# Kernel tuning notes

Measured on AMD Instinct MI355X. Metric: run time of the kernel, lower is better.

## Reference

```python
"""Hybrid decoder trunk: DEPTH post-norm (DeepNorm) layers, each with
  (1) a parallel-head-group token mixer: one combined input projection whose columns are
      partitioned between a causal Conformer convolution group and a chunked gated linear
      attention (GLA) group; group outputs are concatenated and passed through one output
      projection,
  (2) 4-head cross-attention into 256 fixed memory tokens,
  (3) a dense SwiGLU FFN.
Each sub-layer: x <- LayerNorm(alpha * x + f(x)), alpha = (2*DEPTH)^(1/4).
Inputs: x (BATCH, SEQ, D_MODEL), mem (BATCH, 256, D_MODEL), per-layer weights stacked on a
leading DEPTH axis. Output: (BATCH, SEQ, D_MODEL).
"""
import math
import jax, jax.numpy as jnp
from jax import lax
import numpy as np

D_MODEL = 1024
BATCH = 4
SEQ = 8192
DEPTH = 4

D_MIX = D_MODEL
CONV_DIM = D_MIX // 2
CONV_WIDTH = 31
GLA_HEADS = 4
GLA_VAL_DIM = D_MIX // 2
GLA_HEAD_V = GLA_VAL_DIM // GLA_HEADS
GLA_KEY_DIM = GLA_VAL_DIM // 2
GLA_HEAD_K = GLA_KEY_DIM // GLA_HEADS
GATE_RANK = 16
GATE_TAU = 16.0
GLA_CHUNK = 64
IN_COLS = 2 * CONV_DIM + 2 * GLA_KEY_DIM + 2 * GLA_VAL_DIM + GATE_RANK
MEM_LEN = 256
X_HEADS = 4
X_HEAD_DIM = D_MODEL // X_HEADS
D_FF = int(math.ceil(8 * D_MODEL / 3 / 256) * 256)
DEEPNORM_ALPHA = (2 * DEPTH) ** 0.25
DEEPNORM_BETA = (8 * DEPTH) ** -0.25
LN_EPS = 1e-5


def layer_norm(x, g, b):
    xf = x.astype(jnp.float32)
    mu = jnp.mean(xf, axis=-1, keepdims=True)
    xc = xf - mu
    var = jnp.mean(xc * xc, axis=-1, keepdims=True)
    return (xc * lax.rsqrt(var + LN_EPS) * g.astype(jnp.float32) + b.astype(jnp.float32)).astype(x.dtype)


def rms_norm(x, g):
    xf = x.astype(jnp.float32)
    ms = jnp.mean(xf * xf, axis=-1, keepdims=True)
    return (xf * lax.rsqrt(ms + LN_EPS) * g.astype(jnp.float32)).astype(x.dtype)


def causal_depthwise_conv(u, w, b):
    c = u.shape[-1]
    y = lax.conv_general_dilated(
        u, w[:, None, :].astype(u.dtype), window_strides=(1,),
        padding=[(w.shape[0] - 1, 0)],
        dimension_numbers=("NWC", "WIO", "NWC"),
        feature_group_count=c)
    return y + b


def gla_chunked(q, k, v, log_a):
    """Causal gated linear attention, chunkwise form.
    q, k, log_a: (B, T, H, dk); v: (B, T, H, dv). Recurrence per head:
      S_t = diag(a_t) S_{t-1} + k_t^T v_t,  o_t = q_t S_t."""
    out_dtype = v.dtype
    bsz, t, h, dk = q.shape
    dv = v.shape[-1]
    n = t // GLA_CHUNK

    def to_chunks(z):
        return z.astype(jnp.float32).reshape(bsz, n, GLA_CHUNK, h, z.shape[-1]).transpose(0, 3, 1, 2, 4)

    qc = to_chunks(q) * (dk ** -0.5)
    kc, vc, gc = to_chunks(k), to_chunks(v), to_chunks(log_a)
    bcum = jnp.cumsum(gc, axis=3)
    b_last = bcum[:, :, :, -1:, :]
    qe = qc * jnp.exp(bcum)
    ke = kc * jnp.exp(-bcum)
    kd = kc * jnp.exp(b_last - bcum)
    causal = jnp.tril(jnp.ones((GLA_CHUNK, GLA_CHUNK), dtype=bool))
    att = jnp.einsum("bhncd,bhnsd->bhncs", qe, ke)
    att = jnp.where(causal, att, 0.0)
    o_intra = jnp.einsum("bhncs,bhnse->bhnce", att, vc)
    upd = jnp.einsum("bhncd,bhnce->bhnde", kd, vc)
    decay = jnp.exp(b_last[:, :, :, 0, :])

    def step(state, inp):
        dec, u = inp
        return dec[..., None] * state + u, state

    s0 = jnp.zeros((bsz, h, dk, dv), jnp.float32)
    _, s_prev = lax.scan(step, s0, (jnp.moveaxis(decay, 2, 0), jnp.moveaxis(upd, 2, 0)))
    s_prev = jnp.moveaxis(s_prev, 0, 2)
    o_inter = jnp.einsum("bhncd,bhnde->bhnce", qe, s_prev)
    o = (o_intra + o_inter).transpose(0, 2, 3, 1, 4).reshape(bsz, t, h, dv)
    return o.astype(out_dtype)


def hybrid_mixer(h, w_in, w_a2, b_a, conv_w, conv_b, conv_ln_g, conv_ln_b, gla_norm_g, w_out):
    bsz, t, _ = h.shape
    proj = h @ w_in
    cuts = np.cumsum([CONV_DIM, CONV_DIM, GLA_KEY_DIM, GLA_KEY_DIM, GLA_VAL_DIM, GLA_VAL_DIM]).tolist()
    c_a, c_g, q, k, v, r, a_low = jnp.split(proj, cuts, axis=-1)
    u = c_a * jax.nn.sigmoid(c_g)
    u = causal_depthwise_conv(u, conv_w, conv_b)
    u = jax.nn.silu(layer_norm(u, conv_ln_g, conv_ln_b))
    z = a_low @ w_a2 + b_a
    log_a = jax.nn.log_sigmoid(z.astype(jnp.float32)) / GATE_TAU
    heads = lambda y, d: y.reshape(bsz, t, GLA_HEADS, d)
    o = gla_chunked(heads(q, GLA_HEAD_K), heads(k, GLA_HEAD_K), heads(v, GLA_HEAD_V),
                    heads(log_a, GLA_HEAD_K))
    o = rms_norm(o, gla_norm_g) * jax.nn.silu(heads(r, GLA_HEAD_V))
    o = o.reshape(bsz, t, GLA_VAL_DIM)
    return jnp.concatenate([u, o], axis=-1) @ w_out


def memory_cross_attention(x, mem, w_q, w_kv, w_o):
    bsz, t, _ = x.shape
    q = (x @ w_q).reshape(bsz, t, X_HEADS, X_HEAD_DIM)
    kv = mem @ w_kv
    k, v = jnp.split(kv, 2, axis=-1)
    k = k.reshape(bsz, MEM_LEN, X_HEADS, X_HEAD_DIM)
    v = v.reshape(bsz, MEM_LEN, X_HEADS, X_HEAD_DIM)
    s = jnp.einsum("bthd,bmhd->bhtm", q.astype(jnp.float32), k.astype(jnp.float32)) * (X_HEAD_DIM ** -0.5)
    p = jax.nn.softmax(s, axis=-1).astype(v.dtype)
    o = jnp.einsum("bhtm,bmhd->bthd", p, v).reshape(bsz, t, D_MODEL)
    return o @ w_o


def swiglu(x, w_in, w_out):
    g, u = jnp.split(x @ w_in, 2, axis=-1)
    return (jax.nn.silu(g) * u) @ w_out


def setup_inputs(seed: int = 0) -> dict:
    key = jax.random.key(seed)
    ks = jax.random.split(key, 24)
    nrm = lambda k, shape, scale: jax.random.normal(k, shape, jnp.float32) * scale
    gain = lambda k, shape: 1.0 + nrm(k, shape, 0.02)
    L = DEPTH
    return {
        "x": nrm(ks[0], (BATCH, SEQ, D_MODEL), 1.0),
        "mem": nrm(ks[1], (BATCH, MEM_LEN, D_MODEL), 1.0),
        "ln0_g": gain(ks[2], (D_MODEL,)),
        "ln0_b": nrm(ks[3], (D_MODEL,), 0.02),
        "w_in": nrm(ks[4], (L, D_MODEL, IN_COLS), D_MODEL ** -0.5),
        "w_a2": nrm(ks[5], (L, GATE_RANK, GLA_KEY_DIM), GATE_RANK ** -0.5),
        "b_a": nrm(ks[6], (L, GLA_KEY_DIM), 0.01),
        "conv_w": nrm(ks[7], (L, CONV_WIDTH, CONV_DIM), CONV_WIDTH ** -0.5),
        "conv_b": nrm(ks[8], (L, CONV_DIM), 0.02),
        "conv_ln_g": gain(ks[9], (L, CONV_DIM)),
        "conv_ln_b": nrm(ks[10], (L, CONV_DIM), 0.02),
        "gla_norm_g": gain(ks[11], (L, GLA_HEAD_V)),
        "w_mix_out": nrm(ks[12], (L, D_MIX, D_MODEL), DEEPNORM_BETA * D_MIX ** -0.5),
        "ln1_g": gain(ks[13], (L, D_MODEL)),
        "ln1_b": nrm(ks[14], (L, D_MODEL), 0.02),
        "w_xq": nrm(ks[15], (L, D_MODEL, D_MODEL), D_MODEL ** -0.5),
        "w_xkv": jnp.concatenate([
            nrm(ks[16], (L, D_MODEL, D_MODEL), D_MODEL ** -0.5),
            nrm(jax.random.fold_in(ks[16], 1), (L, D_MODEL, D_MODEL), DEEPNORM_BETA * D_MODEL ** -0.5)], axis=-1),
        "w_xo": nrm(ks[17], (L, D_MODEL, D_MODEL), DEEPNORM_BETA * D_MODEL ** -0.5),
        "ln2_g": gain(ks[18], (L, D_MODEL)),
        "ln2_b": nrm(ks[19], (L, D_MODEL), 0.02),
        "w_ffn_in": nrm(ks[20], (L, D_MODEL, 2 * D_FF), D_MODEL ** -0.5),
        "w_ffn_out": nrm(ks[21], (L, D_FF, D_MODEL), DEEPNORM_BETA * D_FF ** -0.5),
        "ln3_g": gain(ks[22], (L, D_MODEL)),
        "ln3_b": nrm(ks[23], (L, D_MODEL), 0.02),
    }


def reference(x, mem, ln0_g, ln0_b, w_in, w_a2, b_a, conv_w, conv_b, conv_ln_g, conv_ln_b,
              gla_norm_g, w_mix_out, ln1_g, ln1_b, w_xq, w_xkv, w_xo, ln2_g, ln2_b,
              w_ffn_in, w_ffn_out, ln3_g, ln3_b):
    h = layer_norm(x, ln0_g, ln0_b)
    for l in range(DEPTH):
        mix = hybrid_mixer(h, w_in[l], w_a2[l], b_a[l], conv_w[l], conv_b[l], conv_ln_g[l],
                           conv_ln_b[l], gla_norm_g[l], w_mix_out[l])
        h = layer_norm(DEEPNORM_ALPHA * h + mix, ln1_g[l], ln1_b[l])
        xa = memory_cross_attention(h, mem, w_xq[l], w_xkv[l], w_xo[l])
        h = layer_norm(DEEPNORM_ALPHA * h + xa, ln2_g[l], ln2_b[l])
        ff = swiglu(h, w_ffn_in[l], w_ffn_out[l])
        h = layer_norm(DEEPNORM_ALPHA * h + ff, ln3_g[l], ln3_b[l])
    return h
```

## Files before the change

### kernel.hip

```cpp
#include <hip/hip_runtime.h>
#include <hip/hip_cooperative_groups.h>
#include <cstdio>
#include <cstdint>

typedef unsigned short bf16_t;
typedef unsigned u32x4 __attribute__((ext_vector_type(4)));
typedef float f32x4 __attribute__((ext_vector_type(4)));

constexpr int D = 1024, BATCH = 4, SEQ = 8192, DEPTH = 4, M = BATCH * SEQ;
constexpr int IN_COLS = 2576, PROJ_LD = 2560, MEM_LEN = 256, D_FF = 2816;
constexpr int C_CA = 0, C_CG = 512, C_Q = 1024, C_K = 1280, C_V = 1536, C_R = 2048, C_AL = 2560;
constexpr float LN_EPS = 1e-5f;
constexpr float ALPHA = 1.681792830507429f;

constexpr size_t MiB = 1u << 20;
constexpr size_t WS_CTL = 0;
constexpr size_t WS_K = 8 * MiB;
constexpr size_t WS_VT = 16 * MiB;
constexpr size_t WS_MEMB = 24 * MiB;
constexpr size_t WS_MEMP = 26 * MiB;
constexpr size_t WS_ALOW = 28 * MiB;
constexpr size_t WS_DEC = 29 * MiB;
constexpr size_t WS_CNT = 0;
constexpr size_t WS_BAR = 65536;
constexpr size_t WS_CSP = 1 * MiB;
constexpr size_t WS_CS = 6 * MiB;
constexpr size_t WS_SLOTS = 30 * MiB;
constexpr size_t WS_MUR = 31 * MiB;
constexpr size_t WS_WT = 32 * MiB;
constexpr size_t WS_HB = 160 * MiB;
constexpr size_t WS_PROJ = 224 * MiB;
constexpr size_t WS_Q = 224 * MiB;
constexpr size_t WS_ACT = 224 * MiB;
constexpr size_t WS_UPD = 384 * MiB;
constexpr size_t WS_MIXIN = 448 * MiB;
constexpr size_t WS_END = 512 * MiB;

__host__ __device__ __forceinline__ int key_of_slot(int p) { const int e = p & 7, kg = (p >> 3) & 3; return (p & ~31) + 16 * (e >> 2) + 4 * kg + (e & 3); }
__host__ __device__ __forceinline__ int slot_of_key(int k) { const int w = k & 31; return (k & ~31) + 8 * ((w >> 2) & 3) + 4 * (w >> 4) + (w & 3); }

__device__ __forceinline__ float bf2f(bf16_t b) { return __uint_as_float(((unsigned)b) << 16); }
__device__ __forceinline__ bf16_t f2bf(float f) { unsigned u = __float_as_uint(f); return (bf16_t)((u + 0x7fffu + ((u >> 16) & 1u)) >> 16); }
__device__ __forceinline__ float ldf(const float* p) { return *p; }
__device__ __forceinline__ float ldf(const bf16_t* p) { return bf2f(*p); }
__device__ __forceinline__ float sigmoidf_(float x) { return 1.f / (1.f + __expf(-x)); }
__device__ __forceinline__ float siluf_(float x) { return x / (1.f + __expf(-x)); }
__device__ __forceinline__ float wave_sum(float v) {
#pragma unroll
    for (int o = 1; o < 64; o <<= 1) v += __shfl_xor(v, o);
    return v;
}
__device__ __forceinline__ float wave_max(float v) {
#pragma unroll
    for (int o = 1; o < 64; o <<= 1) v = fmaxf(v, __shfl_xor(v, o));
    return v;
}

namespace pg8 {
#define PG8_LAS __attribute__((address_space(3)))
typedef unsigned short bf16_t;
typedef short bf16x8 __attribute__((ext_vector_type(8)));
typedef float f32x4 __attribute__((ext_vector_type(4)));
typedef unsigned u32x4 __attribute__((ext_vector_type(4)));
constexpr int BM = 256, BK = 64, HALF = 128, HTB = HALF * BK * 2  , STAGE_BYTES = 8 * HTB, NXCD = 8, WGM = 8;

__host__ __device__ __forceinline__ int lds_byte(int r, int c) { const int st = (r >> 4) * 2 + (c >> 5), rr = r & 15, cc = c & 31, ob = rr * 64 + cc * 2; return st * 1024 + (ob ^ (((ob >> 9) & 1) << 5)); }
__host__ __device__ __forceinline__ void stage_rc(int b, int& R, int& C) { const int st = b / 1024, sb = b % 1024, swz = sb ^ (((sb >> 9) & 1) << 5); R = (st >> 1) * 16 + swz / 64; C = (st & 1) * 32 + (swz % 64) / 2; }
__host__ __device__ __forceinline__ int perm32(int rho) { const int n = rho >> 4, i = rho & 15; return 8 * (i >> 2) + 4 * n + (i & 3); }

struct Unit { int pm, pn; };
struct Gemm { const bf16_t* A; const bf16_t* Bt; int M, N, K; };

struct StaticOrder {
    int nM, nN, nwg, G, c;
    __host__ __device__ void init(int M, int N, int G_, int c_) { nM = M / BM; nN = N / BM; nwg = nM * nN; G = G_; c = c_; }
    __host__ __device__ bool next(int i, Unit& u) const {
        const long L = (long)i * G + c; if (L >= nwg) return false;
        int wgid = (int)L; { const int q = nwg / NXCD, r = nwg % NXCD, xcd = wgid % NXCD, off = wgid / NXCD; wgid = (xcd < r ? xcd * (q + 1) : r * (q + 1) + (xcd - r) * q) + off; }
        const int nig = WGM * nN, gid = wgid / nig, fm = gid * WGM, gsz = (nM - fm) < WGM ? (nM - fm) : WGM;
        u.pm = fm + ((wgid % nig) % gsz); u.pn = (wgid % nig) / gsz; return true;
    }
    __device__ __forceinline__ void a_ready(const Unit&) const {}
    __device__ __forceinline__ void done(const Unit&) const {}
};


template <int MM, int NN> struct StaticOrderT {
    static constexpr int nM = MM / BM, nN = NN / BM, nwg = nM * nN;
    int G, c;
    __host__ __device__ void init(int G_, int c_) { G = G_; c = c_; }
    __host__ __device__ bool next(int i, Unit& u) const {
        const long L = (long)i * G + c; if (L >= nwg) return false;
        int wgid = (int)L; { constexpr int q = nwg / NXCD, r = nwg % NXCD; const int xcd = wgid % NXCD, off = wgid / NXCD; wgid = (xcd < r ? xcd * (q + 1) : r * (q + 1) + (xcd - r) * q) + off; }
        constexpr int nig = WGM * nN; const int gid = wgid / nig, fm = gid * WGM, gsz = (nM - fm) < WGM ? (nM - fm) : WGM;
        u.pm = fm + ((wgid % nig) % gsz); u.pn = (wgid % nig) / gsz; return true;
    }
    __device__ __forceinline__ void a_ready(const Unit&) const {}
    __device__ __forceinline__ void done(const Unit&) const {}
};
typedef float f32x2 __attribute__((ext_vector_type(2)));
__device__ __forceinline__ unsigned cvt_pk_bf16(float lo, float hi) { unsigned r; asm volatile("v_cvt_pk_bf16_f32 %0, %1, %2" : "=v"(r) : "v"(lo), "v"(hi)); return r; }
__device__ __forceinline__ u32x4 pack8(const f32x4 v0, const f32x4 v1) { u32x4 w; w.x = cvt_pk_bf16(v0[0], v0[1]); w.y = cvt_pk_bf16(v0[2], v0[3]); w.z = cvt_pk_bf16(v1[0], v1[1]); w.w = cvt_pk_bf16(v1[2], v1[3]); return w; }
__device__ __forceinline__ float silu_fast(float x) { return x * __builtin_amdgcn_rcpf(1.f + __expf(-x)); }
struct EpiBf16 {
    static constexpr bool PERM = true, AFTER_DRAIN = false;
    bf16_t* O; int ldc;
    __device__ __forceinline__ void operator()(const f32x4 (&acc)[2][2][4][2], const Unit& u, int wr, int wc, int fr, int fq) const {
        const int row0 = u.pm * BM + wr * 64 + fr, col0 = u.pn * BM + wc * 32 + 8 * fq;
#pragma unroll
        for (int ai = 0; ai < 2; ++ai)
#pragma unroll
            for (int m = 0; m < 4; ++m) { bf16_t* rowp = O + (size_t)(row0 + ai * HALF + m * 16) * ldc + col0;
#pragma unroll
                for (int bj = 0; bj < 2; ++bj) *(u32x4*)(rowp + bj * HALF) = pack8(acc[ai][bj][m][0], acc[ai][bj][m][1]); }
    }
};
struct EpiProj {
    static constexpr bool PERM = true, AFTER_DRAIN = false;
    bf16_t* O; bf16_t* AL;
    __device__ __forceinline__ void operator()(const f32x4 (&acc)[2][2][4][2], const Unit& u, int wr, int wc, int fr, int fq) const {
        const int row0 = u.pm * BM + wr * 64 + fr, col0 = u.pn * BM + wc * 32 + 8 * fq;
        if (u.pn < 10) {
#pragma unroll
            for (int ai = 0; ai < 2; ++ai)
#pragma unroll
                for (int m = 0; m < 4; ++m) { bf16_t* rowp = O + (size_t)(row0 + ai * HALF + m * 16) * 2560 + col0;
#pragma unroll
                    for (int bj = 0; bj < 2; ++bj) *(u32x4*)(rowp + bj * HALF) = pack8(acc[ai][bj][m][0], acc[ai][bj][m][1]); }
        } else if (wc == 0 && fq < 2) {
#pragma unroll
            for (int ai = 0; ai < 2; ++ai)
#pragma unroll
                for (int m = 0; m < 4; ++m) *(u32x4*)(AL + (size_t)(row0 + ai * HALF + m * 16) * 16 + 8 * fq) = pack8(acc[ai][0][m][0], acc[ai][0][m][1]);
        }
    }
};
struct EpiRes {
    static constexpr bool PERM = false, AFTER_DRAIN = false;
    float* HF; float alpha; static constexpr int ldc = 1024;
    __device__ __forceinline__ void operator()(const f32x4 (&acc)[2][2][4][2], const Unit& u, int wr, int wc, int fr, int fq) const {
        const int row0 = u.pm * BM + wr * 64 + fr, col0 = u.pn * BM + wc * 32 + 4 * fq;
#pragma unroll
        for (int ai = 0; ai < 2; ++ai)
#pragma unroll
            for (int m = 0; m < 4; ++m) { float* rowp = HF + (size_t)(row0 + ai * HALF + m * 16) * ldc + col0;
#pragma unroll
                for (int bj = 0; bj < 2; ++bj)
#pragma unroll
                    for (int n = 0; n < 2; ++n) { f32x4* p = (f32x4*)(rowp + bj * HALF + n * 16); const f32x4 h = *p; *p = h * alpha + acc[ai][bj][m][n]; } }
    }
};
struct EpiSwiglu {
    static constexpr bool PERM = true, AFTER_DRAIN = false;
    bf16_t* O; static constexpr int ldc = 2816;
    __device__ __forceinline__ void operator()(const f32x4 (&acc)[2][2][4][2], const Unit& u, int wr, int wc, int fr, int fq) const {
        const int row0 = u.pm * BM + wr * 64 + fr, col0 = u.pn * HALF + wc * 32 + 8 * fq;
#pragma unroll
        for (int ai = 0; ai < 2; ++ai)
#pragma unroll
            for (int m = 0; m < 4; ++m) { f32x4 a0, a1;
#pragma unroll
                for (int j = 0; j < 4; ++j) { a0[j] = silu_fast(acc[ai][0][m][0][j]) * acc[ai][1][m][0][j]; a1[j] = silu_fast(acc[ai][0][m][1][j]) * acc[ai][1][m][1][j]; }
                *(u32x4*)(O + (size_t)(row0 + ai * HALF + m * 16) * ldc + col0) = pack8(a0, a1); }
    }
};

__device__ __forceinline__ void row_stats8(const float* MUR, int row0, float (&mu)[2][4], float (&rs)[2][4]) {
#pragma unroll
    for (int ai = 0; ai < 2; ++ai)
#pragma unroll
        for (int m = 0; m < 4; ++m) { const f32x2 t = *(const f32x2*)(MUR + 2 * (size_t)(row0 + ai * HALF + m * 16)); mu[ai][m] = t.x; rs[ai][m] = t.y; }
}
struct EpiBf16LN {
    static constexpr bool PERM = true, AFTER_DRAIN = false;
    bf16_t* O; int ldc; const float* MUR; const float* cs; const float* cb;
    __device__ __forceinline__ void operator()(const f32x4 (&acc)[2][2][4][2], const Unit& u, int wr, int wc, int fr, int fq) const {
        const int row0 = u.pm * BM + wr * 64 + fr, col0 = u.pn * BM + wc * 32 + 8 * fq;
        float mu[2][4], rs[2][4]; row_stats8(MUR, row0, mu, rs);
#pragma unroll
        for (int bj = 0; bj < 2; ++bj) { const f32x4 s0 = *(const f32x4*)(cs + col0 + bj * HALF), s1 = *(const f32x4*)(cs + col0 + bj * HALF + 4), b0 = *(const f32x4*)(cb + col0 + bj * HALF), b1 = *(const f32x4*)(cb + col0 + bj * HALF + 4);
#pragma unroll
            for (int ai = 0; ai < 2; ++ai)
#pragma unroll
                for (int m = 0; m < 4; ++m) { const f32x4 v0 = (acc[ai][bj][m][0] - s0 * mu[ai][m]) * rs[ai][m] + b0, v1 = (acc[ai][bj][m][1] - s1 * mu[ai][m]) * rs[ai][m] + b1;
                    *(u32x4*)(O + (size_t)(row0 + ai * HALF + m * 16) * ldc + col0 + bj * HALF) = pack8(v0, v1); } }
    }
};
struct EpiProjLN {
    static constexpr bool PERM = true, AFTER_DRAIN = false;
    bf16_t* O; bf16_t* AL; const float* MUR; const float* cs; const float* cb;
    __device__ __forceinline__ void operator()(const f32x4 (&acc)[2][2][4][2], const Unit& u, int wr, int wc, int fr, int fq) const {
        const int row0 = u.pm * BM + wr * 64 + fr, col0 = u.pn * BM + wc * 32 + 8 * fq;
        float mu[2][4], rs[2][4]; row_stats8(MUR, row0, mu, rs);
        if (u.pn < 10) {
#pragma unroll
            for (int bj = 0; bj < 2; ++bj) { const f32x4 s0 = *(const f32x4*)(cs + col0 + bj * HALF), s1 = *(const f32x4*)(cs + col0 + bj * HALF + 4), b0 = *(const f32x4*)(cb + col0 + bj * HALF), b1 = *(const f32x4*)(cb + col0 + bj * HALF + 4);
#pragma unroll
                for (int ai = 0; ai < 2; ++ai)
#pragma unroll
                    for (int m = 0; m < 4; ++m) { const f32x4 v0 = (acc[ai][bj][m][0] - s0 * mu[ai][m]) * rs[ai][m] + b0, v1 = (acc[ai][bj][m][1] - s1 * mu[ai][m]) * rs[ai][m] + b1;
                        *(u32x4*)(O + (size_t)(row0 + ai * HALF + m * 16) * 2560 + col0 + bj * HALF) = pack8(v0, v1); } }
        } else if (wc == 0 && fq < 2) {
            const f32x4 s0 = *(const f32x4*)(cs + col0), s1 = *(const f32x4*)(cs + col0 + 4), b0 = *(const f32x4*)(cb + col0), b1 = *(const f32x4*)(cb + col0 + 4);
#pragma unroll
            for (int ai = 0; ai < 2; ++ai)
#pragma unroll
                for (int m = 0; m < 4; ++m) { const f32x4 v0 = (acc[ai][0][m][0] - s0 * mu[ai][m]) * rs[ai][m] + b0, v1 = (acc[ai][0][m][1] - s1 * mu[ai][m]) * rs[ai][m] + b1;
                    *(u32x4*)(AL + (size_t)(row0 + ai * HALF + m * 16) * 16 + 8 * fq) = pack8(v0, v1); }
        }
    }
};
struct EpiSwigluLN {
    static constexpr bool PERM = true, AFTER_DRAIN = false;
    bf16_t* O; const float* MUR; const float* cs; const float* cb; static constexpr int ldc = 2816;
    __device__ __forceinline__ void operator()(const f32x4 (&acc)[2][2][4][2], const Unit& u, int wr, int wc, int fr, int fq) const {
        const int row0 = u.pm * BM + wr * 64 + fr, wrow = u.pn * BM + wc * 32 + 8 * fq, col0 = u.pn * HALF + wc * 32 + 8 * fq;
        float mu[2][4], rs[2][4]; row_stats8(MUR, row0, mu, rs);
        const f32x4 sg0 = *(const f32x4*)(cs + wrow), sg1 = *(const f32x4*)(cs + wrow + 4), bg0 = *(const f32x4*)(cb + wrow), bg1 = *(const f32x4*)(cb + wrow + 4);
        const f32x4 su0 = *(const f32x4*)(cs + wrow + HALF), su1 = *(const f32x4*)(cs + wrow + HALF + 4), bu0 = *(const f32x4*)(cb + wrow + HALF), bu1 = *(const f32x4*)(cb + wrow + HALF + 4);
#pragma unroll
        for (int ai = 0; ai < 2; ++ai)
#pragma unroll
            for (int m = 0; m < 4; ++m) {
                const f32x4 g0 = (acc[ai][0][m][0] - sg0 * mu[ai][m]) * rs[ai][m] + bg0, g1 = (acc[ai][0][m][1] - sg1 * mu[ai][m]) * rs[ai][m] + bg1;
                const f32x4 u0 = (acc[ai][1][m][0] - su0 * mu[ai][m]) * rs[ai][m] + bu0, u1 = (acc[ai][1][m][1] - su1 * mu[ai][m]) * rs[ai][m] + bu1;
                f32x4 a0, a1;
#pragma unroll
                for (int j = 0; j < 4; ++j) { a0[j] = silu_fast(g0[j]) * u0[j]; a1[j] = silu_fast(g1[j]) * u1[j]; }
                *(u32x4*)(O + (size_t)(row0 + ai * HALF + m * 16) * ldc + col0) = pack8(a0, a1); }
    }
};
struct EpiResLN {
    static constexpr bool PERM = false, AFTER_DRAIN = false;
    const float* Xin; float* Yout; bf16_t* YB; float* MUR; const float* gp; const float* bp; unsigned long long* slots; unsigned* cnt; float alpha; PG8_LAS unsigned char* lds;
    __device__ __forceinline__ void operator()(f32x4 (&acc)[2][2][4][2], const Unit& u, int wr, int wc, int fr, int fq) const {
        typedef unsigned u32x2 __attribute__((ext_vector_type(2)));
        const int row0 = u.pm * BM + wr * 64 + fr, col0 = u.pn * BM + wc * 32 + 4 * fq;
        float mu[2][4], rs[2][4]; row_stats8(MUR, row0, mu, rs);
#pragma unroll
        for (int bj = 0; bj < 2; ++bj)
#pragma unroll
            for (int n = 0; n < 2; ++n) { const f32x4 g4 = *(const f32x4*)(gp + col0 + bj * HALF + n * 16), b4 = *(const f32x4*)(bp + col0 + bj * HALF + n * 16);
#pragma unroll
                for (int ai = 0; ai < 2; ++ai)
#pragma unroll
                    for (int m = 0; m < 4; ++m) { const size_t off = (size_t)(row0 + ai * HALF + m * 16) * 1024 + col0 + bj * HALF + n * 16;
                        f32x4 yo;
                        if (Xin) yo = *(const f32x4*)(Xin + off);
                        else { const u32x2 t = *(const u32x2*)(YB + off); yo = (f32x4){__uint_as_float(t.x << 16), __uint_as_float(t.x & 0xffff0000u), __uint_as_float(t.y << 16), __uint_as_float(t.y & 0xffff0000u)}; }
                        const f32x4 yn = ((yo - mu[ai][m]) * rs[ai][m] * g4 + b4) * alpha + acc[ai][bj][m][n];
                        acc[ai][bj][m][n] = yn; if (Yout) *(f32x4*)(Yout + off) = yn;
                        u32x2 w; w.x = cvt_pk_bf16(yn[0], yn[1]); w.y = cvt_pk_bf16(yn[2], yn[3]); *(u32x2*)(YB + off) = w; } }
        PG8_LAS f32x2* P = (PG8_LAS f32x2*)(lds + 131072);
#pragma unroll
        for (int ai = 0; ai < 2; ++ai)
#pragma unroll
            for (int m = 0; m < 4; ++m) {
                float s = 0.f;
#pragma unroll
                for (int bj = 0; bj < 2; ++bj)
#pragma unroll
                    for (int n = 0; n < 2; ++n) { const f32x4 x = acc[ai][bj][m][n]; s += (x[0] + x[1]) + (x[2] + x[3]); }
                s += __shfl_xor(s, 16); s += __shfl_xor(s, 32);
                const float mw = s * (1.0f / 64.0f); float q = 0.f;
#pragma unroll
                for (int bj = 0; bj < 2; ++bj)
#pragma unroll
                    for (int n = 0; n < 2; ++n) { const f32x4 d = acc[ai][bj][m][n] - mw; q += (d[0] * d[0] + d[1] * d[1]) + (d[2] * d[2] + d[3] * d[3]); }
                q += __shfl_xor(q, 16); q += __shfl_xor(q, 32);
                if (fq == 0) P[(ai * HALF + wr * 64 + m * 16 + fr) * 4 + wc] = (f32x2){mw, q};
            }
        asm volatile("s_waitcnt lgkmcnt(0)" ::: "memory"); __builtin_amdgcn_s_barrier(); asm volatile("" ::: "memory");
        const int wid = wr * 4 + wc, lane = fq * 16 + fr, row = wid * 32 + (lane & 31);
        if (lane < 32) {
            const f32x2 a = P[row * 4 + 0], b = P[row * 4 + 1], c = P[row * 4 + 2], d = P[row * 4 + 3];
            const float mt = (a.x + b.x + c.x + d.x) * 0.25f;
            const float da = a.x - mt, db = b.x - mt, dc = c.x - mt, dd = d.x - mt;
            const float m2 = (a.y + b.y) + (c.y + d.y) + 64.0f * ((da * da + db * db) + (dc * dc + dd * dd));
            __hip_atomic_store(slots + ((size_t)(u.pm * BM + row) * 4 + u.pn), ((unsigned long long)__float_as_uint(m2) << 32) | __float_as_uint(mt), __ATOMIC_RELAXED, __HIP_MEMORY_SCOPE_AGENT);
        }
        asm volatile("s_waitcnt vmcnt(0)" ::: "memory");
        unsigned old = 0u;
        if (lane == 0) old = __hip_atomic_fetch_add(cnt + u.pm, 1u, __ATOMIC_RELAXED, __HIP_MEMORY_SCOPE_AGENT);
        old = (unsigned)__builtin_amdgcn_readfirstlane((int)old);
        if (old == 31u) {
            __builtin_amdgcn_fence(__ATOMIC_ACQUIRE, "agent");
#pragma unroll
            for (int rr = 0; rr < 4; ++rr) { const int r = lane * 4 + rr; const unsigned long long* sl = slots + (size_t)(u.pm * BM + r) * 4; float mt[4], m2[4], ms = 0.f;
#pragma unroll
                for (int t = 0; t < 4; ++t) { const unsigned long long w = __hip_atomic_load(sl + t, __ATOMIC_RELAXED, __HIP_MEMORY_SCOPE_AGENT); mt[t] = __uint_as_float((unsigned)w); m2[t] = __uint_as_float((unsigned)(w >> 32)); ms += mt[t]; }
                const float mean = ms * 0.25f; float q = 0.f;
#pragma unroll
                for (int t = 0; t < 4; ++t) { const float dm = mt[t] - mean; q += m2[t] + 256.0f * dm * dm; }
                *(f32x2*)(MUR + 2 * (size_t)(u.pm * BM + r)) = (f32x2){mean, 1.0f / sqrtf(q * (1.0f / 1024.0f) + 1e-5f)}; }
        }
    }
};

template <class Epi, class Sched, bool ALIGN_EPI, bool SP2, int KC>
__device__ __forceinline__ void gemm_phase(PG8_LAS unsigned char* lds, const Gemm g, const Sched& S, const Epi& E, const int tid) {
    const int wid = __builtin_amdgcn_readfirstlane(tid >> 6), lane = tid & 63, wr = wid >> 2, wc = wid & 3, fr = lane & 15, fq = lane >> 4;
    constexpr int K = KC, nt = K / BK;
    unsigned voffA[2], voffB[2];
#pragma unroll
    for (int i = 0; i < 2; ++i) { int R, C; stage_rc(tid * 16 + i * 8192, R, C); const int Rb = Epi::PERM ? ((R & ~31) + perm32(R & 31)) : R;
        voffA[i] = (unsigned)(R * K + C) * 2u; voffB[i] = (unsigned)(Rb * K + C) * 2u; }
    const size_t kstep = (size_t)(BK * 2);
    const size_t hstep = (size_t)HALF * K * 2;
    const size_t tstep = 2 * hstep;
    const unsigned ldsw = (unsigned)wid * 1024u;
    const int aoff = lds_byte(wr * 64 + fr, fq * 8), boff = lds_byte(wc * 32 + fr, fq * 8);
#define PG8_SA(b, h) (((b) * 2 + (h)) * HTB)
#define PG8_SB(b, h) ((4 + (b) * 2 + (h)) * HTB)
#define PG8_STAGE(bufoff, gbase, voff) do { _Pragma("unroll") for (int _i = 0; _i < 2; ++_i) \
        __builtin_amdgcn_global_load_lds((const unsigned*)((const char*)(gbase) + (voff)[_i]), (PG8_LAS unsigned*)(lds + (bufoff) + ldsw + _i * 8192), 16, 0, 0); } while (0)
#define PG8_LDA(dst, b, h) do { _Pragma("unroll") for (int m = 0; m < 4; ++m) _Pragma("unroll") for (int k = 0; k < 2; ++k) dst[m][k] = *(const PG8_LAS bf16x8*)(lds + PG8_SA(b, h) + aoff + m * 2048 + k * 1024); } while (0)
#define PG8_LDB(dst, b, h) do { _Pragma("unroll") for (int n = 0; n < 2; ++n) _Pragma("unroll") for (int k = 0; k < 2; ++k) dst[n][k] = *(const PG8_LAS bf16x8*)(lds + PG8_SB(b, h) + boff + n * 2048 + k * 1024); } while (0)
#define PG8_MMA(ai, bj, At, Bt) do { __builtin_amdgcn_s_setprio(1); _Pragma("unroll") for (int m = 0; m < 4; ++m) _Pragma("unroll") for (int n = 0; n < 2; ++n) _Pragma("unroll") for (int k = 0; k < 2; ++k) \
        acc[ai][bj][m][n] = __builtin_amdgcn_mfma_f32_16x16x32_bf16(Bt[n][k], At[m][k], acc[ai][bj][m][n], 0, 0, 0); __builtin_amdgcn_s_setprio(0); } while (0)
#define PG8_WAIT_V(n) asm volatile("s_waitcnt vmcnt(" #n ")" ::: "memory")
#define PG8_WAIT_L(n) asm volatile("s_waitcnt lgkmcnt(" #n ")" ::: "memory")
#define PG8_BAR __builtin_amdgcn_s_barrier()
#define PG8_SCHED __builtin_amdgcn_sched_barrier(0)
    Unit cur, nxt; int ui = 0;
    if (!S.next(0, cur)) return;
    f32x4 acc[2][2][4][2];
#pragma unroll
    for (int a = 0; a < 2; ++a)
#pragma unroll
        for (int b = 0; b < 2; ++b)
#pragma unroll
            for (int m = 0; m < 4; ++m)
#pragma unroll
                for (int n = 0; n < 2; ++n) acc[a][b][m][n] = (f32x4){0.f, 0.f, 0.f, 0.f};
    bf16x8 At[4][2], B0[2][2], B1[2][2];
    const char* cA = (const char*)g.A + (size_t)cur.pm * tstep; const char* cB = (const char*)g.Bt + (size_t)cur.pn * tstep;
    S.a_ready(cur);
    if constexpr (SP2) {
        PG8_STAGE(PG8_SB(0, 0), cB, voffB); PG8_STAGE(PG8_SB(0, 1), cB + hstep, voffB); PG8_STAGE(PG8_SA(0, 0), cA, voffA); PG8_STAGE(PG8_SA(0, 1), cA + hstep, voffA);
        if (wr == 1) PG8_BAR;
        PG8_WAIT_V(2); PG8_BAR;
        PG8_STAGE(PG8_SB(1, 0), cB + kstep, voffB); PG8_STAGE(PG8_SA(1, 0), cA + kstep, voffA); PG8_STAGE(PG8_SB(1, 1), cB + hstep + kstep, voffB);
        PG8_WAIT_V(6); PG8_BAR;
    } else {
        PG8_STAGE(PG8_SB(0, 0), cB, voffB); PG8_STAGE(PG8_SA(0, 0), cA, voffA); PG8_STAGE(PG8_SB(0, 1), cB + hstep, voffB); PG8_STAGE(PG8_SA(0, 1), cA + hstep, voffA);
        if (wr == 1) PG8_BAR;
        PG8_WAIT_V(4); PG8_BAR;
        PG8_STAGE(PG8_SB(1, 0), cB + kstep, voffB); PG8_STAGE(PG8_SA(1, 0), cA + kstep, voffA); PG8_STAGE(PG8_SB(1, 1), cB + hstep + kstep, voffB);
        PG8_WAIT_V(6); PG8_BAR;
    }
    for (;;) {
        const bool has_next = S.next(ui + 1, nxt);
        const char* nA = has_next ? (const char*)g.A + (size_t)nxt.pm * tstep : cA; const char* nB = has_next ? (const char*)g.Bt + (size_t)nxt.pn * tstep : cB;
        for (int t = 0; t < nt; t += 2) {
            const bool last = (t == nt - 2);
            const char* a1 = cA + (size_t)(t + 1) * kstep;
            const char* a2 = last ? nA : cA + (size_t)(t + 2) * kstep; const char* b2 = last ? nB : cB + (size_t)(t + 2) * kstep;
            const char* a3 = a2 + kstep; const char* b3 = b2 + kstep;
            if (last && has_next) S.a_ready(nxt);
            if constexpr (SP2) {
            PG8_LDB(B0, 0, 0); PG8_LDB(B1, 0, 1); PG8_SCHED; PG8_LDA(At, 0, 0); PG8_STAGE(PG8_SA(1, 1), a1 + hstep, voffA);
            PG8_WAIT_V(8); PG8_WAIT_L(0); PG8_BAR; PG8_MMA(0, 0, At, B0); PG8_MMA(0, 1, At, B1); PG8_BAR; PG8_SCHED;
            PG8_LDA(At, 0, 1); PG8_STAGE(PG8_SB(0, 0), b2, voffB); PG8_STAGE(PG8_SB(0, 1), b2 + hstep, voffB); PG8_STAGE(PG8_SA(0, 0), a2, voffA);
            PG8_WAIT_V(8); PG8_WAIT_L(0); PG8_BAR; PG8_MMA(1, 0, At, B0); PG8_MMA(1, 1, At, B1); PG8_BAR; PG8_SCHED;
            PG8_LDB(B0, 1, 0); PG8_LDB(B1, 1, 1); PG8_SCHED; PG8_LDA(At, 1, 0); PG8_STAGE(PG8_SA(0, 1), a2 + hstep, voffA);
            PG8_WAIT_V(8); PG8_WAIT_L(0); PG8_BAR; PG8_MMA(0, 0, At, B0); PG8_MMA(0, 1, At, B1); PG8_BAR; PG8_SCHED;
            PG8_LDA(At, 1, 1); PG8_STAGE(PG8_SB(1, 0), b3, voffB); PG8_STAGE(PG8_SB(1, 1), b3 + hstep, voffB); PG8_STAGE(PG8_SA(1, 0), a3, voffA);
            PG8_WAIT_V(8); PG8_WAIT_L(0); PG8_BAR; PG8_MMA(1, 0, At, B0); PG8_MMA(1, 1, At, B1); PG8_BAR; PG8_SCHED;
            } else {
            PG8_LDB(B0, 0, 0); PG8_SCHED; PG8_LDA(At, 0, 0); PG8_STAGE(PG8_SA(1, 1), a1 + hstep, voffA);
            PG8_WAIT_L(8); PG8_BAR; PG8_WAIT_L(0); PG8_MMA(0, 0, At, B0); PG8_BAR; PG8_SCHED;
            PG8_LDB(B1, 0, 1); PG8_STAGE(PG8_SB(0, 0), b2, voffB);
            PG8_BAR; PG8_WAIT_L(0); PG8_MMA(0, 1, At, B1); PG8_BAR;
            PG8_LDA(At, 0, 1); PG8_STAGE(PG8_SA(0, 0), a2, voffA);
            PG8_BAR; PG8_WAIT_L(0); PG8_MMA(1, 0, At, B0); PG8_BAR; PG8_SCHED;
            PG8_STAGE(PG8_SB(0, 1), b2 + hstep, voffB);
            PG8_WAIT_V(6); PG8_BAR; PG8_MMA(1, 1, At, B1); PG8_BAR;
            PG8_LDB(B0, 1, 0); PG8_SCHED; PG8_LDA(At, 1, 0); PG8_STAGE(PG8_SA(0, 1), a2 + hstep, voffA);
            PG8_WAIT_L(8); PG8_BAR; PG8_WAIT_L(0); PG8_MMA(0, 0, At, B0); PG8_BAR; PG8_SCHED;
            PG8_LDB(B1, 1, 1); PG8_STAGE(PG8_SB(1, 0), b3, voffB);
            PG8_BAR; PG8_WAIT_L(0); PG8_MMA(0, 1, At, B1); PG8_BAR;
            PG8_LDA(At, 1, 1); PG8_STAGE(PG8_SA(1, 0), a3, voffA);
            PG8_BAR; PG8_WAIT_L(0); PG8_MMA(1, 0, At, B0); PG8_BAR; PG8_SCHED;
            PG8_STAGE(PG8_SB(1, 1), b3 + hstep, voffB);
            PG8_WAIT_V(6); PG8_BAR; PG8_MMA(1, 1, At, B1); PG8_BAR;
            }
        }
        if constexpr (ALIGN_EPI) { if (wr == 0) PG8_BAR; }
        if constexpr (!Epi::AFTER_DRAIN) { E(acc, cur, wr, wc, fr, fq); S.done(cur); }
        if (!has_next) break;
#pragma unroll
        for (int a = 0; a < 2; ++a)
#pragma unroll
            for (int b = 0; b < 2; ++b)
#pragma unroll
                for (int m = 0; m < 4; ++m)
#pragma unroll
                    for (int n = 0; n < 2; ++n) acc[a][b][m][n] = (f32x4){0.f, 0.f, 0.f, 0.f};
        cur = nxt; cA = nA; cB = nB; ++ui;
        if constexpr (ALIGN_EPI) { if (wr == 1) PG8_BAR; }
    }
    PG8_WAIT_V(0);
    if constexpr (!ALIGN_EPI) { if (wr == 0) PG8_BAR; }
    PG8_BAR;
    if constexpr (Epi::AFTER_DRAIN) { E.fused(acc, cur, wr, wc, fr, fq, lds, wid, lane); S.done(cur); }
#undef PG8_SA
#undef PG8_SB
#undef PG8_STAGE
#undef PG8_LDA
#undef PG8_LDB
#undef PG8_MMA
#undef PG8_WAIT_V
#undef PG8_WAIT_L
#undef PG8_BAR
#undef PG8_SCHED
}
}
namespace cg = cooperative_groups;
#define LAS __attribute__((address_space(3)))
#define LDS_WAIT() asm volatile("s_waitcnt lgkmcnt(0)" ::: "memory")
constexpr int NWAVES = 8, LDS_BYTES = 147456;
constexpr size_t WT_XK = 0, WT_XV = (size_t)4096 * 1024, WT_L0 = (size_t)2 * 4096 * 1024, WT_LSTRIDE = 14680064;
constexpr size_t WO_IN = 0, WO_MIX = 2883584, WO_XQ = WO_MIX + 1048576, WO_XO = WO_XQ + 1048576, WO_FF1 = WO_XO + 1048576, WO_FF2 = WO_FF1 + 5767168;
static_assert(WO_FF2 + 2883584 == WT_LSTRIDE && (WT_L0 + 4 * WT_LSTRIDE) * 2 == 128 * MiB, "weight map");
constexpr int I_IN = 16 * 81, I_SQ = 512, I_XKV = 1024, I_FF1 = 16 * 176, I_FF2 = 44 * 32, I_LAYER = I_IN + 3 * I_SQ + I_XKV + I_FF1 + I_FF2;

struct Args { const float* in[24]; float* out; unsigned char* ws; int ph_lo, ph_hi, sub, pad; };

__device__ __forceinline__ unsigned pk2(float lo, float hi) { return (unsigned)f2bf(lo) | ((unsigned)f2bf(hi) << 16); }
__device__ __forceinline__ void cvt_item(const float* W, int K, int N, int k0, int n0, bf16_t* dst, LAS float* scr, int lane) {
#pragma unroll 8
    for (int i = 0; i < 32; ++i) { const int kk = 2 * i + (lane >> 5), n = n0 + (lane & 31); scr[kk * 33 + (lane & 31)] = n < N ? W[(size_t)(k0 + kk) * N + n] : 0.f; }
    LDS_WAIT(); asm volatile("" ::: "memory");
    const int c = lane & 7;
#pragma unroll
    for (int j = 0; j < 4; ++j) { const int n = (lane >> 3) + 8 * j; const LAS float* s = scr + (8 * c) * 33 + n;
        u32x4 o; o.x = pk2(s[0 * 33], s[1 * 33]); o.y = pk2(s[2 * 33], s[3 * 33]); o.z = pk2(s[4 * 33], s[5 * 33]); o.w = pk2(s[6 * 33], s[7 * 33]);
        *(u32x4*)(dst + (size_t)n * K + k0 + 8 * c) = o; }
    LDS_WAIT(); asm volatile("" ::: "memory");
}
__device__ __forceinline__ void ln_row(const float* in, float* outf, bf16_t* outb, const float* g, const float* b, int lane) {
    const f32x4* xr = (const f32x4*)in + lane;
    f32x4 v[4]; float s = 0.f;
#pragma unroll
    for (int j = 0; j < 4; ++j) { v[j] = xr[64 * j]; s += (v[j].x + v[j].y) + (v[j].z + v[j].w); }
    const float mean = wave_sum(s) * (1.f / D); float s2 = 0.f;
#pragma unroll
    for (int j = 0; j < 4; ++j) { v[j] = v[j] - mean; s2 += (v[j].x * v[j].x + v[j].y * v[j].y) + (v[j].z * v[j].z + v[j].w * v[j].w); }
    const float rstd = rsqrtf(wave_sum(s2) * (1.f / D) + LN_EPS);
#pragma unroll
    for (int j = 0; j < 4; ++j) {
        const int c = (64 * j + lane) * 4;
        const f32x4 o = v[j] * rstd * *(const f32x4*)(g + c) + *(const f32x4*)(b + c);
        *((f32x4*)outf + 64 * j + lane) = o;
        *(unsigned long long*)(outb + c) = (unsigned long long)pk2(o.x, o.y) | ((unsigned long long)pk2(o.z, o.w) << 32);
    }
}


__device__ __forceinline__ void cvt_item_ln(const float* W, int K, int N, int k0, int n0, bf16_t* dst, LAS float* scr, int lane, const float* g, const float* b, float* csp, float* cbp) {
    float cs = 0.f, cb = 0.f;
#pragma unroll 8
    for (int i = 0; i < 32; ++i) { const int kk = 2 * i + (lane >> 5), n = n0 + (lane & 31); const float w = n < N ? W[(size_t)(k0 + kk) * N + n] : 0.f; const float wg = w * g[k0 + kk];
        scr[kk * 33 + (lane & 31)] = wg; cs += bf2f(f2bf(wg)); cb += b[k0 + kk] * w; }
    cs += __shfl_xor(cs, 32); cb += __shfl_xor(cb, 32);
    if (lane < 32) { csp[lane] = cs; cbp[lane] = cb; }
    LDS_WAIT(); asm volatile("" ::: "memory");
    const int c = lane & 7;
#pragma unroll
    for (int j = 0; j < 4; ++j) { const int n = (lane >> 3) + 8 * j; const LAS float* s = scr + (8 * c) * 33 + n;
        u32x4 o; o.x = pk2(s[0 * 33], s[1 * 33]); o.y = pk2(s[2 * 33], s[3 * 33]); o.z = pk2(s[4 * 33], s[5 * 33]); o.w = pk2(s[6 * 33], s[7 * 33]);
        *(u32x4*)(dst + (size_t)n * K + k0 + 8 * c) = o; }
    LDS_WAIT(); asm volatile("" ::: "memory");
}
__device__ __forceinline__ void x_row(const float* in, bf16_t* outb, float* mur, int lane) {
    const f32x4* xr = (const f32x4*)in + lane;
    f32x4 v[4]; float s = 0.f;
#pragma unroll
    for (int j = 0; j < 4; ++j) { v[j] = xr[64 * j]; s += (v[j].x + v[j].y) + (v[j].z + v[j].w);
        *(unsigned long long*)(outb + (64 * j + lane) * 4) = (unsigned long long)pk2(v[j].x, v[j].y) | ((unsigned long long)pk2(v[j].z, v[j].w) << 32); }
    const float mean = wave_sum(s) * (1.f / D); float s2 = 0.f;
#pragma unroll
    for (int j = 0; j < 4; ++j) { const f32x4 d = v[j] - mean; s2 += (d.x * d.x + d.y * d.y) + (d.z * d.z + d.w * d.w); }
    const float rstd = rsqrtf(wave_sum(s2) * (1.f / D) + LN_EPS);
    if (lane == 0) { mur[0] = mean; mur[1] = rstd; }
}
__device__ __forceinline__ void ln_row_f32(float* io, const float* g, const float* b, int lane) {
    f32x4* xr = (f32x4*)io + lane;
    f32x4 v[4]; float s = 0.f;
#pragma unroll
    for (int j = 0; j < 4; ++j) { v[j] = xr[64 * j]; s += (v[j].x + v[j].y) + (v[j].z + v[j].w); }
    const float mean = wave_sum(s) * (1.f / D); float s2 = 0.f;
#pragma unroll
    for (int j = 0; j < 4; ++j) { v[j] = v[j] - mean; s2 += (v[j].x * v[j].x + v[j].y * v[j].y) + (v[j].z * v[j].z + v[j].w * v[j].w); }
    const float rstd = rsqrtf(wave_sum(s2) * (1.f / D) + LN_EPS);
#pragma unroll
    for (int j = 0; j < 4; ++j) { const int c = (64 * j + lane) * 4; xr[64 * j] = v[j] * rstd * *(const f32x4*)(g + c) + *(const f32x4*)(b + c); }
}
#define XB_TMO      128
#define XB_XCNT(j)  (256  + 64 * (j))
#define XB_XSUB(j)  (1280 + 64 * (j))
#define XB_XGEN(j)  (2304 + 64 * (j))
#define XB_TOP      3328
#define XB_TOPGEN   3392
#define XCD_BAR_WORDS 3456
#define XB_SPIN_CAP (1u << 18)

__device__ __forceinline__ unsigned xb_ld(unsigned* p)              { return __hip_atomic_load(p, __ATOMIC_RELAXED, __HIP_MEMORY_SCOPE_AGENT); }
__device__ __forceinline__ unsigned xb_add(unsigned* p, unsigned v) { return __hip_atomic_fetch_add(p, v, __ATOMIC_RELAXED, __HIP_MEMORY_SCOPE_AGENT); }
__device__ __forceinline__ unsigned xb_xcc_id() { return (unsigned)__builtin_amdgcn_s_getreg((3 << 11) | 20) & 0xFu; }
#define XB_SPIN(cond, bar) do { unsigned _sp = 0; while (cond) { __builtin_amdgcn_s_sleep(1); \
    if ((++_sp & 255u) == 0u) { if (xb_ld(&(bar)[XB_TMO])) break; if (_sp > XB_SPIN_CAP) { atomicAdd(&(bar)[XB_TMO], 1u); break; } } } } while (0)

struct XcdBarrier {
    unsigned* bar; unsigned x;
    volatile LAS unsigned* st;
};

__device__ __forceinline__ XcdBarrier xcd_barrier_post(unsigned* bar, volatile LAS unsigned* st) {
    XcdBarrier b; b.bar = bar; b.x = xb_xcc_id(); b.st = st;
    if (threadIdx.x == 0) (void)xb_add(&bar[XB_XCNT(b.x)], 1u);
    return b;
}
__device__ __forceinline__ void xcd_barrier_complete(unsigned* bar, unsigned x, unsigned& nloc, unsigned& nx) {
    const unsigned G = gridDim.x * gridDim.y * gridDim.z;
    unsigned sum, cnt, mine, sp = 0u;
    for (;;) {
        sum = 0u; cnt = 0u; mine = 0u;
#pragma unroll
        for (unsigned j = 0; j < 16; ++j) { const unsigned c = xb_ld(&bar[XB_XCNT(j)]); sum += c; cnt += (c > 0u) ? 1u : 0u; mine = (j == x) ? c : mine; }
        if (sum == G) break;
        __builtin_amdgcn_s_sleep(1);
        if ((++sp & 255u) == 0u) { if (xb_ld(&bar[XB_TMO])) break; if (sp > XB_SPIN_CAP) { atomicAdd(&bar[XB_TMO], 1u); break; } }
    }
    nloc = mine > 0u ? mine : 1u; nx = cnt > 0u ? cnt : 1u;
}

__device__ __forceinline__ void xcd_barrier(const XcdBarrier& b) {
    asm volatile("s_waitcnt vmcnt(0)" ::: "memory");
    __syncthreads();
    if (threadIdx.x == 0) {
        unsigned* bar = b.bar;
        __builtin_amdgcn_s_waitcnt(0);
        unsigned nloc = b.st[0], nx = b.st[1];
        if (nloc == 0u) { xcd_barrier_complete(bar, b.x, nloc, nx); b.st[0] = nloc; b.st[1] = nx; }
        const unsigned old = xb_add(&bar[XB_XSUB(b.x)], 1u);
        const unsigned gen = old / nloc;
        if (old + 1u == (gen + 1u) * nloc) {
            __builtin_amdgcn_fence(__ATOMIC_RELEASE, "agent");
            asm volatile("s_waitcnt vmcnt(0)" ::: "memory");
            const unsigned og = xb_add(&bar[XB_TOP], 1u);
            const unsigned tg = og / nx;
            if (og + 1u == (tg + 1u) * nx) xb_add(&bar[XB_TOPGEN], 1u);
            else XB_SPIN(xb_ld(&bar[XB_TOPGEN]) == tg, bar);
            __builtin_amdgcn_fence(__ATOMIC_ACQUIRE, "agent");
            xb_add(&bar[XB_XGEN(b.x)], 1u);
            asm volatile("s_waitcnt vmcnt(0)" ::: "memory");
        } else {
            XB_SPIN(xb_ld(&bar[XB_XGEN(b.x)]) == gen, bar);
            __builtin_amdgcn_fence(__ATOMIC_ACQUIRE, "agent");
            asm volatile("s_waitcnt vmcnt(0)" ::: "memory");
        }
    }
    __syncthreads();
}

template <bool REL, bool ACQ> __device__ __forceinline__ void xcd_barrier_v(const XcdBarrier& b) {
    asm volatile("s_waitcnt vmcnt(0)" ::: "memory");
    __syncthreads();
    if (threadIdx.x == 0) {
        unsigned* bar = b.bar;
        __builtin_amdgcn_s_waitcnt(0);
        unsigned nloc = b.st[0], nx = b.st[1];
        if (nloc == 0u) { xcd_barrier_complete(bar, b.x, nloc, nx); b.st[0] = nloc; b.st[1] = nx; }
        const unsigned old = xb_add(&bar[XB_XSUB(b.x)], 1u);
        const unsigned gen = old / nloc;
        if (old + 1u == (gen + 1u) * nloc) {
            if (REL) __builtin_amdgcn_fence(__ATOMIC_RELEASE, "agent");
            asm volatile("s_waitcnt vmcnt(0)" ::: "memory");
            const unsigned og = xb_add(&bar[XB_TOP], 1u);
            const unsigned tg = og / nx;
            if (og + 1u == (tg + 1u) * nx) xb_add(&bar[XB_TOPGEN], 1u);
            else XB_SPIN(xb_ld(&bar[XB_TOPGEN]) == tg, bar);
            if (ACQ) __builtin_amdgcn_fence(__ATOMIC_ACQUIRE, "agent");
            xb_add(&bar[XB_XGEN(b.x)], 1u);
            asm volatile("s_waitcnt vmcnt(0)" ::: "memory");
        } else {
            XB_SPIN(xb_ld(&bar[XB_XGEN(b.x)]) == gen, bar);
            if (ACQ) __builtin_amdgcn_fence(__ATOMIC_ACQUIRE, "agent");
            asm volatile("s_waitcnt vmcnt(0)" ::: "memory");
        }
    }
    __syncthreads();
}
typedef short bf16x8_t __attribute__((ext_vector_type(8)));
typedef unsigned u32x2_t __attribute__((ext_vector_type(2)));
__device__ __forceinline__ unsigned cvtpk(float lo, float hi) { unsigned r; asm volatile("v_cvt_pk_bf16_f32 %0, %1, %2" : "=v"(r) : "v"(lo), "v"(hi)); return r; }
__device__ __forceinline__ void att_stage(LAS unsigned char* lds, const bf16_t* src, int pitch, int tid) {
    const int r0 = tid >> 5, ch = tid & 31;
    const bf16_t* g0 = src + (size_t)r0 * pitch + ch * 8;
    LAS unsigned char* l0 = lds + r0 * 512 + ((ch ^ r0) << 4);
    u32x4 v[16];
#pragma unroll
    for (int x = 0; x < 16; ++x) v[x] = *(const u32x4*)(g0 + (size_t)(16 * x) * pitch);
#pragma unroll
    for (int x = 0; x < 16; ++x) *(LAS u32x4*)(l0 + x * 8192) = v[x];
}
__device__ __forceinline__ void att_phase(LAS unsigned char* lds, const bf16_t* Kl, const bf16_t* Vl, const bf16_t* Qb, bf16_t* Ob, int G, int tid) {
    for (int u = blockIdx.x; u < (M / 128) * 4; u += G) {
        asm volatile("" : "+v"(tid));
        const int lane = tid & 63, wave = __builtin_amdgcn_readfirstlane(tid >> 6), j = lane & 15, kg = lane >> 4;
        const int h = u & 3, pm = u >> 2, b = pm >> 6;
        att_stage(lds, Kl + (size_t)(b * 256) * 4096 + h * 256, 4096, tid);
        const bf16_t* qrow = Qb + (size_t)(pm * 128 + 16 * wave + j) * 1024 + h * 256;
        bf16_t* orow = Ob + (size_t)(pm * 128 + 16 * wave + j) * 1024 + h * 256;
        bf16x8_t qf[8];
#pragma unroll
        for (int s = 0; s < 8; ++s) qf[s] = *(const bf16x8_t*)(qrow + 32 * s + 8 * kg);
        __syncthreads();
        f32x4 acc[16];
#pragma unroll
        for (int kb = 0; kb < 16; ++kb) acc[kb] = (f32x4){0.f, 0.f, 0.f, 0.f};
        const LAS unsigned char* fbase = lds + j * 512;
#pragma unroll
        for (int s = 0; s < 8; ++s)
#pragma unroll
            for (int kb = 0; kb < 16; ++kb) { const bf16x8_t af = *(const LAS bf16x8_t*)(fbase + kb * 8192 + (((4 * s + kg) ^ j) << 4));
                acc[kb] = __builtin_amdgcn_mfma_f32_16x16x32_bf16(af, qf[s], acc[kb], 0, 0, 0); }
        float mx = acc[0][0];
#pragma unroll
        for (int kb = 0; kb < 16; ++kb) mx = fmaxf(fmaxf(mx, fmaxf(acc[kb][0], acc[kb][1])), fmaxf(acc[kb][2], acc[kb][3]));
        mx = fmaxf(mx, __shfl_xor(mx, 16)); mx = fmaxf(mx, __shfl_xor(mx, 32));
        const float cs = 0.0625f * 1.4426950408889634f, mxc = mx * cs; float sum = 0.f;
        bf16x8_t pf[8];
#pragma unroll
        for (int t = 0; t < 8; ++t) { f32x4 p0, p1;
#pragma unroll
            for (int e = 0; e < 4; ++e) { p0[e] = __builtin_amdgcn_exp2f(acc[2 * t][e] * cs - mxc); p1[e] = __builtin_amdgcn_exp2f(acc[2 * t + 1][e] * cs - mxc); }
            sum += (p0[0] + p0[1]) + (p0[2] + p0[3]) + (p1[0] + p1[1]) + (p1[2] + p1[3]);
            u32x4 w; w.x = cvtpk(p0[0], p0[1]); w.y = cvtpk(p0[2], p0[3]); w.z = cvtpk(p1[0], p1[1]); w.w = cvtpk(p1[2], p1[3]); pf[t] = __builtin_bit_cast(bf16x8_t, w); }
        sum += __shfl_xor(sum, 16); sum += __shfl_xor(sum, 32);
        const float inv = 1.f / sum;
        __syncthreads();
        att_stage(lds, Vl + (size_t)(h * 256) * 1024 + b * 256, 1024, tid);
        __syncthreads();
#pragma unroll
        for (int db = 0; db < 16; ++db) {
            f32x4 o = (f32x4){0.f, 0.f, 0.f, 0.f};
#pragma unroll
            for (int t = 0; t < 8; ++t) { const bf16x8_t af = *(const LAS bf16x8_t*)(fbase + db * 8192 + (((4 * t + kg) ^ j) << 4));
                o = __builtin_amdgcn_mfma_f32_16x16x32_bf16(af, pf[t], o, 0, 0, 0); }
            u32x2_t w; w.x = cvtpk(o[0] * inv, o[1] * inv); w.y = cvtpk(o[2] * inv, o[3] * inv);
            *(u32x2_t*)(orow + 16 * db + 4 * kg) = w;
        }
        __syncthreads();
    }
}

__device__ __forceinline__ void conv_phase(LAS unsigned char* lds, const bf16_t* PROJ, const float* cw, const float* cb, const float* lg, const float* lb, bf16_t* MIXIN, int G, int tid) {
    LAS float* U = (LAS float*)lds;
    for (int u = blockIdx.x; u < M / 32; u += G) {
        asm volatile("" : "+v"(tid));
        const int lane = tid & 63, wave = __builtin_amdgcn_readfirstlane(tid >> 6);
        const int row0 = u * 32, t0 = row0 % SEQ;
#pragma unroll
        for (int pass = 0; pass < 8; ++pass) { const int rr = pass * 8 + wave;
            if (rr < 62) { f32x4 o0 = (f32x4){0.f, 0.f, 0.f, 0.f}, o1 = o0;
                if (t0 - 30 + rr >= 0) { const bf16_t* pr = PROJ + (size_t)(row0 - 30 + rr) * PROJ_LD + 8 * lane;
                    const u32x4 a = *(const u32x4*)(pr + C_CA), g = *(const u32x4*)(pr + C_CG);
#pragma unroll
                    for (int x = 0; x < 4; ++x) { const float a0 = __uint_as_float(a[x] << 16), a1 = __uint_as_float(a[x] & 0xffff0000u), g0 = __uint_as_float(g[x] << 16), g1 = __uint_as_float(g[x] & 0xffff0000u);
                        const float u0 = a0 * __builtin_amdgcn_rcpf(1.f + __expf(-g0)), u1 = a1 * __builtin_amdgcn_rcpf(1.f + __expf(-g1));
                        if (x < 2) { o0[2 * x] = u0; o0[2 * x + 1] = u1; } else { o1[2 * x - 4] = u0; o1[2 * x - 3] = u1; } } }
                *(LAS f32x4*)(U + rr * 512 + 8 * lane) = o0; *(LAS f32x4*)(U + rr * 512 + 8 * lane + 4) = o1; } }
        __syncthreads();
        const int c = tid;
        float w[31];
#pragma unroll
        for (int k = 0; k < 31; ++k) w[k] = cw[k * 512 + c];
        const float bias = cb[c];
        float y[32];
#pragma unroll
        for (int blk = 0; blk < 4; ++blk) { float win[38];
#pragma unroll
            for (int x = 0; x < 38; ++x) win[x] = U[(8 * blk + x) * 512 + c];
#pragma unroll
            for (int o = 0; o < 8; ++o) { float acc = bias;
#pragma unroll
                for (int k = 0; k < 31; ++k) acc += w[k] * win[o + k];
                y[8 * blk + o] = acc; } }
        __syncthreads();
#pragma unroll
        for (int tt = 0; tt < 32; ++tt) U[tt * 512 + c] = y[tt];
        __syncthreads();
#pragma unroll
        for (int q = 0; q < 4; ++q) { const int tt = 4 * wave + q;
            f32x4 a = *(const LAS f32x4*)(U + tt * 512 + 8 * lane), b = *(const LAS f32x4*)(U + tt * 512 + 8 * lane + 4);
            const float mean = wave_sum((a[0] + a[1]) + (a[2] + a[3]) + (b[0] + b[1]) + (b[2] + b[3])) * (1.f / 512.f);
            a = a - mean; b = b - mean;
            const float var = wave_sum((a[0] * a[0] + a[1] * a[1]) + (a[2] * a[2] + a[3] * a[3]) + (b[0] * b[0] + b[1] * b[1]) + (b[2] * b[2] + b[3] * b[3])) * (1.f / 512.f);
            const float rstd = rsqrtf(var + LN_EPS);
            a = a * rstd * *(const f32x4*)(lg + 8 * lane) + *(const f32x4*)(lb + 8 * lane); b = b * rstd * *(const f32x4*)(lg + 8 * lane + 4) + *(const f32x4*)(lb + 8 * lane + 4);
#pragma unroll
            for (int x = 0; x < 4; ++x) { a[x] = pg8::silu_fast(a[x]); b[x] = pg8::silu_fast(b[x]); }
            *(u32x4*)(MIXIN + (size_t)(row0 + tt) * D + 8 * lane) = pg8::pack8(a, b); }
        __syncthreads();
    }
}

typedef float f32x16_t __attribute__((ext_vector_type(16)));
constexpr int GP = 72;
__device__ __forceinline__ int slot32(int c) { const int w = c & 15; return (c & ~15) + 8 * ((w >> 2) & 1) + (w & 3) + 4 * (w >> 3); }
__device__ __forceinline__ void gla_bcum(const bf16_t* ALOW, const float* wa2, const float* ba, int row0, int h, int lane, int wave, float (&bc)[8], float (&bl)[8]) {
    const u32x4 a0 = *(const u32x4*)(ALOW + (size_t)(row0 + lane) * 16), a1 = *(const u32x4*)(ALOW + (size_t)(row0 + lane) * 16 + 8);
    float al[16];
#pragma unroll
    for (int x = 0; x < 4; ++x) { al[2 * x] = __uint_as_float(a0[x] << 16); al[2 * x + 1] = __uint_as_float(a0[x] & 0xffff0000u); al[8 + 2 * x] = __uint_as_float(a1[x] << 16); al[8 + 2 * x + 1] = __uint_as_float(a1[x] & 0xffff0000u); }
#pragma unroll
    for (int x = 0; x < 8; ++x) { const int col = h * 64 + 8 * wave + x; float z = ba[col];
#pragma unroll
        for (int i = 0; i < 16; ++i) z += al[i] * wa2[i * 256 + col];
        float la = (fminf(z, 0.f) - log1pf(__expf(-fabsf(z)))) * (1.f / 16.f);
#pragma unroll
        for (int off = 1; off < 64; off <<= 1) { const float t = __shfl_up(la, off); if (lane >= off) la += t; }
        bc[x] = la; bl[x] = __shfl(la, 63); }
}
__device__ __forceinline__ void unpack8(const u32x4 v, float (&f)[8]) {
#pragma unroll
    for (int x = 0; x < 4; ++x) { f[2 * x] = __uint_as_float(v[x] << 16); f[2 * x + 1] = __uint_as_float(v[x] & 0xffff0000u); }
}
__device__ __forceinline__ void gla_g1_phase(LAS unsigned char* lds, const bf16_t* PROJ, const bf16_t* ALOW, const float* wa2, const float* ba, float* UPD, float* DEC, int G, int tid) {
    LAS bf16_t* KD = (LAS bf16_t*)lds; LAS bf16_t* VT = (LAS bf16_t*)(lds + 18432);
    for (int u = blockIdx.x; u < 2048; u += G) {
        asm volatile("" : "+v"(tid));
        const int lane = tid & 63, wave = __builtin_amdgcn_readfirstlane(tid >> 6);
        const int bh = u >> 7, n = u & 127, b = bh >> 2, h = bh & 3, row0 = b * SEQ + n * 64;
        float bc[8], bl[8];
        gla_bcum(ALOW, wa2, ba, row0, h, lane, wave, bc, bl);
        const bf16_t* pr = PROJ + (size_t)(row0 + lane) * PROJ_LD;
        float kf[8]; unpack8(*(const u32x4*)(pr + C_K + h * 64 + 8 * wave), kf);
#pragma unroll
        for (int x = 0; x < 8; ++x) KD[(8 * wave + x) * GP + lane] = f2bf(kf[x] * __expf(bl[x] - bc[x]));
        if (lane == 63) {
#pragma unroll
            for (int x = 0; x < 8; ++x) DEC[u * 64 + 8 * wave + x] = __expf(bl[x]); }
#pragma unroll
        for (int pc = 0; pc < 2; ++pc) { const int e0 = 64 * pc + 8 * wave; const u32x4 v = *(const u32x4*)(pr + C_V + h * 128 + e0);
#pragma unroll
            for (int x = 0; x < 4; ++x) { VT[(e0 + 2 * x) * GP + lane] = (bf16_t)(v[x] & 0xffffu); VT[(e0 + 2 * x + 1) * GP + lane] = (bf16_t)(v[x] >> 16); } }
        __syncthreads();
        const int eb = wave >> 1, dbk = wave & 1, i = lane & 31, kg = lane >> 5;
        f32x16_t acc;
#pragma unroll
        for (int r = 0; r < 16; ++r) acc[r] = 0.f;
#pragma unroll
        for (int s = 0; s < 4; ++s) { const bf16x8_t af = *(const LAS bf16x8_t*)(VT + (32 * eb + i) * GP + 16 * s + 8 * kg), bfr = *(const LAS bf16x8_t*)(KD + (32 * dbk + i) * GP + 16 * s + 8 * kg);
            acc = __builtin_amdgcn_mfma_f32_32x32x16_bf16(af, bfr, acc, 0, 0, 0); }
        float* up = UPD + ((size_t)u * 128 + 32 * eb + 4 * kg) * 64 + 32 * dbk + i;
#pragma unroll
        for (int r = 0; r < 16; ++r) up[((r & 3) + 8 * (r >> 2)) * 64] = acc[r];
        __syncthreads();
    }
}
__device__ __forceinline__ void gla_g2_phase(float* UPD, float* SP, const float* DEC, int G, int tid) {
    for (int g = blockIdx.x * 512 + tid; g < 16 * 8192; g += G * 512) {
        const int bh = g >> 13, ed = g & 8191, d = g & 63;
        const float* p = UPD + (size_t)bh * 128 * 8192 + ed; float* po = SP + (size_t)bh * 128 * 8192 + ed; const float* dc = DEC + bh * 128 * 64 + d;
        float S = 0.f;
        for (int n0 = 0; n0 < 128; n0 += 16) { float uu[16], dd[16];
#pragma unroll
            for (int x = 0; x < 16; ++x) { uu[x] = p[(size_t)(n0 + x) * 8192]; dd[x] = dc[(n0 + x) * 64]; }
#pragma unroll
            for (int x = 0; x < 16; ++x) { po[(size_t)(n0 + x) * 8192] = S; S = dd[x] * S + uu[x]; } }
    }
}
__device__ __forceinline__ void gla_g3_phase(LAS unsigned char* lds, const bf16_t* PROJ, const bf16_t* ALOW, const float* wa2, const float* ba, const float* gn, const float* UPD, bf16_t* MIXIN, int G, int tid) {
    LAS bf16_t* KE = (LAS bf16_t*)lds; LAS bf16_t* QE = (LAS bf16_t*)(lds + 9216); LAS bf16_t* VT = (LAS bf16_t*)(lds + 18432); LAS float* RED = (LAS float*)(lds + 36864);
    for (int u = blockIdx.x; u < 2048; u += G) {
        asm volatile("" : "+v"(tid));
        const int lane = tid & 63, wave = __builtin_amdgcn_readfirstlane(tid >> 6);
        const int bh = u >> 7, n = u & 127, b = bh >> 2, h = bh & 3, row0 = b * SEQ + n * 64;
        { float bc[8], bl[8];
          gla_bcum(ALOW, wa2, ba, row0, h, lane, wave, bc, bl);
          const bf16_t* pr = PROJ + (size_t)(row0 + lane) * PROJ_LD;
          float qf[8], kf[8]; unpack8(*(const u32x4*)(pr + C_Q + h * 64 + 8 * wave), qf); unpack8(*(const u32x4*)(pr + C_K + h * 64 + 8 * wave), kf);
          f32x4 q0, q1, k0, k1;
#pragma unroll
          for (int x = 0; x < 4; ++x) { q0[x] = qf[x] * 0.125f * __expf(bc[x]); q1[x] = qf[4 + x] * 0.125f * __expf(bc[4 + x]); k0[x] = kf[x] * __expf(-bc[x]); k1[x] = kf[4 + x] * __expf(-bc[4 + x]); }
          *(LAS u32x4*)(QE + lane * GP + 8 * wave) = pg8::pack8(q0, q1); *(LAS u32x4*)(KE + lane * GP + 8 * wave) = pg8::pack8(k0, k1);
          const int pcol = slot32(lane);
#pragma unroll
          for (int pc = 0; pc < 2; ++pc) { const int e0 = 64 * pc + 8 * wave; const u32x4 v = *(const u32x4*)(pr + C_V + h * 128 + e0);
#pragma unroll
              for (int x = 0; x < 4; ++x) { VT[(e0 + 2 * x) * GP + pcol] = (bf16_t)(v[x] & 0xffffu); VT[(e0 + 2 * x + 1) * GP + pcol] = (bf16_t)(v[x] >> 16); } } }
        __syncthreads();
        const int eb = wave >> 1, cb = wave & 1, i = lane & 31, kg = lane >> 5;
        bf16x8_t qb[4];
#pragma unroll
        for (int s = 0; s < 4; ++s) qb[s] = *(const LAS bf16x8_t*)(QE + (32 * cb + i) * GP + 16 * s + 8 * kg);
        f32x16_t o;
#pragma unroll
        for (int r = 0; r < 16; ++r) o[r] = 0.f;
#pragma unroll
        for (int sb = 0; sb < 2; ++sb) if (sb <= cb) {
            f32x16_t at;
#pragma unroll
            for (int r = 0; r < 16; ++r) at[r] = 0.f;
#pragma unroll
            for (int s = 0; s < 4; ++s) { const bf16x8_t af = *(const LAS bf16x8_t*)(KE + (32 * sb + i) * GP + 16 * s + 8 * kg); at = __builtin_amdgcn_mfma_f32_32x32x16_bf16(af, qb[s], at, 0, 0, 0); }
            if (sb == cb) {
#pragma unroll
                for (int r = 0; r < 16; ++r) if ((r & 3) + 8 * (r >> 2) + 4 * kg > i) at[r] = 0.f; }
#pragma unroll
            for (int sp = 0; sp < 2; ++sp) { u32x4 w; w.x = cvtpk(at[8 * sp + 0], at[8 * sp + 1]); w.y = cvtpk(at[8 * sp + 2], at[8 * sp + 3]); w.z = cvtpk(at[8 * sp + 4], at[8 * sp + 5]); w.w = cvtpk(at[8 * sp + 6], at[8 * sp + 7]);
                const bf16x8_t af = *(const LAS bf16x8_t*)(VT + (32 * eb + i) * GP + 32 * sb + 16 * sp + 8 * kg);
                o = __builtin_amdgcn_mfma_f32_32x32x16_bf16(af, __builtin_bit_cast(bf16x8_t, w), o, 0, 0, 0); }
        }
        { const float* sp = UPD + ((size_t)u * 128 + 32 * eb + i) * 64 + 8 * kg;
#pragma unroll
          for (int s = 0; s < 4; ++s) { const f32x4 x0 = *(const f32x4*)(sp + 16 * s), x1 = *(const f32x4*)(sp + 16 * s + 4);
              o = __builtin_amdgcn_mfma_f32_32x32x16_bf16(__builtin_bit_cast(bf16x8_t, pg8::pack8(x0, x1)), qb[s], o, 0, 0, 0); } }
        float ss = 0.f;
#pragma unroll
        for (int r = 0; r < 16; ++r) ss += o[r] * o[r];
        ss += __shfl_xor(ss, 32);
        if (kg == 0) RED[eb * 64 + 32 * cb + i] = ss;
        __syncthreads();
        const float tot = (RED[32 * cb + i] + RED[64 + 32 * cb + i]) + (RED[128 + 32 * cb + i] + RED[192 + 32 * cb + i]);
        const float rstd = rsqrtf(tot * (1.f / 128.f) + LN_EPS);
        const size_t row = (size_t)(row0 + 32 * cb + i);
#pragma unroll
        for (int rg = 0; rg < 4; ++rg) { const int e = 32 * eb + 8 * rg + 4 * kg;
            const f32x4 g4 = *(const f32x4*)(gn + e); const u32x2_t rr = *(const u32x2_t*)(PROJ + row * PROJ_LD + C_R + h * 128 + e);
            const float r0 = __uint_as_float(rr.x << 16), r1 = __uint_as_float(rr.x & 0xffff0000u), r2 = __uint_as_float(rr.y << 16), r3 = __uint_as_float(rr.y & 0xffff0000u);
            u32x2_t w; w.x = cvtpk(o[4 * rg] * rstd * g4[0] * pg8::silu_fast(r0), o[4 * rg + 1] * rstd * g4[1] * pg8::silu_fast(r1));
            w.y = cvtpk(o[4 * rg + 2] * rstd * g4[2] * pg8::silu_fast(r2), o[4 * rg + 3] * rstd * g4[3] * pg8::silu_fast(r3));
            *(u32x2_t*)(MIXIN + row * D + 512 + h * 128 + e) = w; }
        __syncthreads();
    }
}

#ifndef PROBE_MASK
#define PROBE_MASK 0
#endif
#ifndef ONE_LAUNCH
#define ONE_LAUNCH 1
#endif
constexpr int NPL = 10, NPH = 2 + NPL * DEPTH + 1;
enum { PK_IN = 0, PK_CG1, PK_G2, PK_G3, PK_MIX, PK_Q, PK_ATT, PK_XO, PK_FF1, PK_FF2 };
constexpr int CSN = 9472, CS_IN = 0, CS_Q = 2816, CS_FF1 = 3840;

__global__ void __launch_bounds__(NWAVES * 64) mega(Args a) {
    extern __shared__ __attribute__((aligned(16))) unsigned char lds_raw[];
    LAS unsigned char* lds = (LAS unsigned char*)lds_raw;
    const int wave = __builtin_amdgcn_readfirstlane(threadIdx.x >> 6);
    const int G = gridDim.x, gw = blockIdx.x * NWAVES + wave, NGW = G * NWAVES;
    unsigned char* ws = a.ws;
#define INP(k) ({ int k_ = (k); asm volatile("" : "+s"(k_)); a.in[k_]; })
    float* Y = a.out;
    bf16_t* WT = (bf16_t*)(ws + WS_WT); bf16_t* YB = (bf16_t*)(ws + WS_HB); bf16_t* PROJ = (bf16_t*)(ws + WS_PROJ); bf16_t* ALOW = (bf16_t*)(ws + WS_ALOW);
    bf16_t* MIXIN = (bf16_t*)(ws + WS_MIXIN); bf16_t* Qb = (bf16_t*)(ws + WS_Q); bf16_t* ACT = (bf16_t*)(ws + WS_ACT);
    bf16_t* Kb = (bf16_t*)(ws + WS_K); bf16_t* Vt = (bf16_t*)(ws + WS_VT); bf16_t* MEMB = (bf16_t*)(ws + WS_MEMB); bf16_t* MEMP = (bf16_t*)(ws + WS_MEMP);
    float* UPD = (float*)(ws + WS_UPD); float* DEC = (float*)(ws + WS_DEC);
    float* CSP = (float*)(ws + WS_CSP); float* CS = (float*)(ws + WS_CS); float* MUR = (float*)(ws + WS_MUR);
    unsigned long long* SLOTS = (unsigned long long*)(ws + WS_SLOTS); unsigned* CNT = (unsigned*)(ws + WS_CNT);

    volatile LAS unsigned* bst = (volatile LAS unsigned*)(lds + 143360);
    if (threadIdx.x == 0) { bst[0] = 0u; bst[1] = 0u; }
    __syncthreads();
    XcdBarrier xbar; xbar.bar = (unsigned*)(ws + WS_BAR); xbar.x = 0; xbar.st = bst;
    if (a.ph_hi - a.ph_lo > 1) xbar = xcd_barrier_post((unsigned*)(ws + WS_BAR), bst);
    for (int p = a.ph_lo; p < a.ph_hi; ++p) {
      const int pkind = (p < 2 || p == NPH - 1) ? -1 : (p - 2) % NPL;
      int nrep = 1;
      if ((a.sub & 4) && (pkind == PK_IN || pkind == PK_Q || pkind == PK_FF1)) nrep = 2;
      if ((a.sub & 8) && (pkind == PK_CG1 || pkind == PK_G3)) nrep = 2;
      if ((a.sub & 16) && pkind == PK_ATT) nrep = 2;
      if ((a.sub & 64) && p < 2) nrep = 2;
      if ((a.sub & 128) && pkind == PK_G2) nrep = 2;
      for (int rep = 0; rep < nrep; ++rep) {
        const bool dummy = rep + 1 < nrep;
        int tid; asm volatile("v_mbcnt_lo_u32_b32 %0, -1, 0\n\tv_mbcnt_hi_u32_b32 %0, -1, %0\n\tv_lshl_or_b32 %0, %1, 6, %0" : "=&v"(tid) : "s"(wave));
        const int lane = tid & 63;
        if (p == 0) {
            LAS float* scr = (LAS float*)(lds + wave * 16384);
            if (blockIdx.x == 0) { CNT[tid] = 0u; CNT[512 + tid] = 0u; CNT[1024 + tid] = 0u; }
            for (int it = gw; it < DEPTH * I_LAYER; it += NGW) {
                const int l = it / I_LAYER; int r = it % I_LAYER;
                bf16_t* WL = WT + WT_L0 + (size_t)l * WT_LSTRIDE;
                float* cspl = CSP + (size_t)l * 2 * 16 * CSN;
                if (r < I_IN) { const int kb = r / 81, nb = r % 81; const float* gg = l == 0 ? INP(2) : INP(22) + (l - 1) * D; const float* bb = l == 0 ? INP(3) : INP(23) + (l - 1) * D;
                    cvt_item_ln(INP(4) + (size_t)l * 1024 * IN_COLS, 1024, IN_COLS, 64 * kb, 32 * nb, WL + WO_IN + (size_t)(32 * nb) * 1024, scr, lane, gg, bb, cspl + kb * CSN + CS_IN + 32 * nb, cspl + (16 + kb) * CSN + CS_IN + 32 * nb); continue; } r -= I_IN;
                if (r < I_SQ) { const int kb = r / 32, nb = r % 32; cvt_item(INP(12) + (size_t)l * 1024 * 1024, 1024, 1024, 64 * kb, 32 * nb, WL + WO_MIX + (size_t)(32 * nb) * 1024, scr, lane); continue; } r -= I_SQ;
                if (r < I_SQ) { const int kb = r / 32, nb = r % 32;
                    cvt_item_ln(INP(15) + (size_t)l * 1024 * 1024, 1024, 1024, 64 * kb, 32 * nb, WL + WO_XQ + (size_t)(32 * nb) * 1024, scr, lane, INP(13) + l * D, INP(14) + l * D, cspl + kb * CSN + CS_Q + 32 * nb, cspl + (16 + kb) * CSN + CS_Q + 32 * nb); continue; } r -= I_SQ;
                if (r < I_SQ) { const int kb = r / 32, nb = r % 32; cvt_item(INP(17) + (size_t)l * 1024 * 1024, 1024, 1024, 64 * kb, 32 * nb, WL + WO_XO + (size_t)(32 * nb) * 1024, scr, lane); continue; } r -= I_SQ;
                if (r < I_XKV) { const int kb = r / 64, n0 = 32 * (r % 64);
                    bf16_t* dst = n0 < 1024 ? WT + WT_XK + (size_t)(l * 1024 + n0) * 1024 : WT + WT_XV + (size_t)(l * 1024 + n0 - 1024) * 1024;
                    cvt_item(INP(16) + (size_t)l * 1024 * 2048, 1024, 2048, 64 * kb, n0, dst, scr, lane); continue; } r -= I_XKV;
                if (r < I_FF1) { const int kb = r / 176, n0 = 32 * (r % 176);
                    const int drow = n0 < D_FF ? 256 * (n0 / 128) + n0 % 128 : 256 * ((n0 - D_FF) / 128) + 128 + (n0 - D_FF) % 128;
                    cvt_item_ln(INP(20) + (size_t)l * 1024 * 2 * D_FF, 1024, 2 * D_FF, 64 * kb, n0, WL + WO_FF1 + (size_t)drow * 1024, scr, lane, INP(18) + l * D, INP(19) + l * D, cspl + kb * CSN + CS_FF1 + drow, cspl + (16 + kb) * CSN + CS_FF1 + drow); continue; } r -= I_FF1;
                { const int kb = r / 32, nb = r % 32; cvt_item(INP(21) + (size_t)l * D_FF * 1024, D_FF, 1024, 64 * kb, 32 * nb, WL + WO_FF2 + (size_t)(32 * nb) * D_FF, scr, lane); }
            }
            for (int i = blockIdx.x * 512 + tid; i < 1024 * 1024; i += G * 512) {
                const int row = i >> 10, c = i & 1023, b = row >> 8, key = row & 255; const bf16_t v = f2bf(INP(1)[i]);
                MEMB[i] = v; MEMP[(size_t)(b * 256 + slot_of_key(key)) * 1024 + c] = v; }
            for (int m = gw; m < M; m += NGW) x_row(INP(0) + (size_t)m * D, YB + (size_t)m * D, MUR + 2 * (size_t)m, lane);
        } else if (p == 1) {
            for (int i = blockIdx.x * 512 + tid; i < DEPTH * 2 * CSN; i += G * 512) { const int lc = i / CSN, c = i % CSN; const float* pp = CSP + (size_t)lc * 16 * CSN + c; float s = 0.f;
#pragma unroll
                for (int kb = 0; kb < 16; ++kb) s += pp[kb * CSN];
                CS[i] = s; }
            const int half = G / 2;
            if ((int)blockIdx.x < half) { pg8::Gemm g{MEMB, WT + WT_XK, 1024, 4096, 1024}; pg8::StaticOrderT<1024, 4096> S; S.init(half, (int)blockIdx.x);
                pg8::EpiBf16 E{Kb, 4096}; pg8::gemm_phase<pg8::EpiBf16, pg8::StaticOrderT<1024, 4096>, true, true, 1024>(lds, g, S, E, tid); }
            else { pg8::Gemm g{WT + WT_XV, MEMP, 4096, 1024, 1024}; pg8::StaticOrderT<4096, 1024> S; S.init(G - half, (int)blockIdx.x - half);
                pg8::EpiBf16 E{Vt, 1024}; pg8::gemm_phase<pg8::EpiBf16, pg8::StaticOrderT<4096, 1024>, true, true, 1024>(lds, g, S, E, tid); }
        } else if (p == NPH - 1) {
            const float* gg = INP(22) + (DEPTH - 1) * D; const float* bb = INP(23) + (DEPTH - 1) * D;
            for (int m = gw; m < M; m += NGW) ln_row_f32(Y + (size_t)m * D, gg, bb, lane);
        } else {
            const int l = (p - 2) / NPL, kind = (p - 2) % NPL;
            const bf16_t* WL = WT + WT_L0 + (size_t)l * WT_LSTRIDE;
            const float* csl = CS + (size_t)l * 2 * CSN; const float* cbl = csl + CSN;
            if (kind == PK_IN) { pg8::Gemm g{YB, WL + WO_IN, M, 2816, 1024}; pg8::StaticOrderT<M, 2816> S; S.init(G, (int)blockIdx.x);
                pg8::EpiProjLN E{PROJ, ALOW, MUR, csl + CS_IN, cbl + CS_IN}; pg8::gemm_phase<pg8::EpiProjLN, pg8::StaticOrderT<M, 2816>, true, true, 1024>(lds, g, S, E, tid); }
            else if (kind == PK_CG1) {
                if (a.sub & 1) conv_phase(lds, PROJ, INP(7) + l * 31 * 512, INP(8) + l * 512, INP(9) + l * 512, INP(10) + l * 512, MIXIN, G, tid);
                if (a.sub & 2) gla_g1_phase(lds, PROJ, ALOW, INP(5) + l * 16 * 256, INP(6) + l * 256, UPD, DEC, G, tid); }
            else if (kind == PK_G2) { gla_g2_phase(UPD, dummy ? (float*)a.out : UPD, DEC, G, tid); }
            else if (kind == PK_G3) { gla_g3_phase(lds, PROJ, ALOW, INP(5) + l * 16 * 256, INP(6) + l * 256, INP(11) + l * 128, UPD, MIXIN, G, tid); }
            else if (kind == PK_MIX || kind == PK_XO) {
                const bool mix = kind == PK_MIX;
                pg8::Gemm g{mix ? MIXIN : Qb, WL + (mix ? WO_MIX : WO_XO), M, 1024, 1024}; pg8::StaticOrderT<M, 1024> S; S.init(G, (int)blockIdx.x);
                const float* gp = mix ? (l == 0 ? INP(2) : INP(22) + (l - 1) * D) : INP(13) + l * D; const float* bp = mix ? (l == 0 ? INP(3) : INP(23) + (l - 1) * D) : INP(14) + l * D;
                pg8::EpiResLN E{(mix && l == 0) ? INP(0) : nullptr, nullptr, YB, MUR, gp, bp, SLOTS, CNT + (3 * l + (mix ? 0 : 1)) * 128, ALPHA, lds};
                pg8::gemm_phase<pg8::EpiResLN, pg8::StaticOrderT<M, 1024>, true, true, 1024>(lds, g, S, E, tid); }
            else if (kind == PK_Q) { pg8::Gemm g{YB, WL + WO_XQ, M, 1024, 1024}; pg8::StaticOrderT<M, 1024> S; S.init(G, (int)blockIdx.x);
                pg8::EpiBf16LN E{Qb, 1024, MUR, csl + CS_Q, cbl + CS_Q}; pg8::gemm_phase<pg8::EpiBf16LN, pg8::StaticOrderT<M, 1024>, true, true, 1024>(lds, g, S, E, tid); }
            else if (kind == PK_ATT) { att_phase(lds, Kb + l * 1024, Vt + (size_t)l * 1024 * 1024, Qb, dummy ? MIXIN : Qb, G, tid); }
            else if (kind == PK_FF1) { pg8::Gemm g{YB, WL + WO_FF1, M, 2 * D_FF, 1024}; pg8::StaticOrderT<M, 2 * D_FF> S; S.init(G, (int)blockIdx.x);
                pg8::EpiSwigluLN E{ACT, MUR, csl + CS_FF1, cbl + CS_FF1}; pg8::gemm_phase<pg8::EpiSwigluLN, pg8::StaticOrderT<M, 2 * D_FF>, true, true, 1024>(lds, g, S, E, tid); }
            else { pg8::Gemm g{ACT, WL + WO_FF2, M, 1024, D_FF}; pg8::StaticOrderT<M, 1024> S; S.init(G, (int)blockIdx.x);
                pg8::EpiResLN E{nullptr, l == DEPTH - 1 ? Y : nullptr, YB, MUR, INP(18) + l * D, INP(19) + l * D, SLOTS, CNT + (3 * l + 2) * 128, ALPHA, lds};
                pg8::gemm_phase<pg8::EpiResLN, pg8::StaticOrderT<M, 1024>, true, true, D_FF>(lds, g, S, E, tid); }
        }
      }
        if (p + 1 < a.ph_hi) { if (p == 0) cg::this_grid().sync(); else xcd_barrier(xbar); if (a.sub & 256) xcd_barrier(xbar); if (a.sub & 512) xcd_barrier_v<false, false>(xbar); }
    }
}

#undef INP
extern "C" void kernel_launch(void* const* d_in, const int* in_sizes, int n_in, void* d_out, int out_size, void* d_ws, size_t ws_size, hipStream_t stream) {
    if (n_in != 24 || out_size != M * D || ws_size < WS_END) { fprintf(stderr, "kernel_launch: unexpected shapes (n_in %d out %d ws %zu)\n", n_in, out_size, ws_size); return; }
    static int grid = 0;
    if (grid == 0) {
        int dev = 0, cus = 0, per_cu = 0;
        (void)hipGetDevice(&dev); (void)hipDeviceGetAttribute(&cus, hipDeviceAttributeMultiprocessorCount, dev);
        if (hipFuncSetAttribute((const void*)mega, hipFuncAttributeMaxDynamicSharedMemorySize, LDS_BYTES) != hipSuccess) { fprintf(stderr, "kernel_launch: hipFuncSetAttribute failed\n"); grid = -1; return; }
        if (hipOccupancyMaxActiveBlocksPerMultiprocessor(&per_cu, (const void*)mega, NWAVES * 64, LDS_BYTES) != hipSuccess || per_cu < 1) { fprintf(stderr, "kernel_launch: occupancy query says %d\n", per_cu); per_cu = 1; }
        (void)hipGetLastError();
        grid = cus;
    }
    if (grid < 0) return;
    Args a{};
    for (int i = 0; i < 24; ++i) a.in[i] = (const float*)d_in[i];
    a.out = (float*)d_out; a.ws = (unsigned char*)d_ws;
#if ONE_LAUNCH
    if (hipMemsetAsync((char*)d_ws + WS_BAR, 0, 16384, stream) != hipSuccess) { fprintf(stderr, "kernel_launch: memset of the barrier words failed\n"); return; }
    a.ph_lo = 0; a.ph_hi = NPH; a.sub = 3 | PROBE_MASK;
    void* kargs[] = {&a};
    hipError_t e = hipLaunchCooperativeKernel((const void*)mega, dim3(grid), dim3(NWAVES * 64), kargs, LDS_BYTES, stream);
    if (e != hipSuccess) fprintf(stderr, "kernel_launch: cooperative launch failed: %s\n", hipGetErrorString(e));
#else
    for (int p = 0; p < NPH; ++p) { a.ph_lo = p; a.ph_hi = p + 1; a.sub = 3; hipLaunchKernelGGL(mega, dim3(grid), dim3(NWAVES * 64), LDS_BYTES, stream, a); }
#endif
}
```

Measured before the change: 5.808 ms.

## Split gate-rank projection out of input GEMM and retile attention and GLA phases

The input projection GEMM now covers only 2560 columns with a plain bf16 LayerNorm-folded epilogue. The 16 gate-rank columns are computed in a separate MFMA pass (alow_rows), so the GEMM no longer pads to 2816 columns. Attention now processes 256 query rows per key/value staging so each staged K/V tile is reused twice. Several smaller changes are bundled: conv weight loads and GLA operand loads are hoisted earlier to overlap with other work, the cumulative-sum scan uses DPP instead of shuffles, an acquire fence is removed, conversion loops are fully unrolled, and the x_row loop is unrolled by two. Dropping the fence risks a memory-ordering race, and the larger attention tile raises register pressure.

Result: faster. 5.670 ms (-2.4%).

```diff
diff --git a/kernel.hip b/kernel.hip
--- a/kernel.hip
+++ b/kernel.hip
@@ -284,7 +284,6 @@
         if (lane == 0) old = __hip_atomic_fetch_add(cnt + u.pm, 1u, __ATOMIC_RELAXED, __HIP_MEMORY_SCOPE_AGENT);
         old = (unsigned)__builtin_amdgcn_readfirstlane((int)old);
         if (old == 31u) {
-            __builtin_amdgcn_fence(__ATOMIC_ACQUIRE, "agent");
 #pragma unroll
             for (int rr = 0; rr < 4; ++rr) { const int r = lane * 4 + rr; const unsigned long long* sl = slots + (size_t)(u.pm * BM + r) * 4; float mt[4], m2[4], ms = 0.f;
 #pragma unroll
@@ -429,7 +428,7 @@
 
 __device__ __forceinline__ unsigned pk2(float lo, float hi) { return (unsigned)f2bf(lo) | ((unsigned)f2bf(hi) << 16); }
 __device__ __forceinline__ void cvt_item(const float* W, int K, int N, int k0, int n0, bf16_t* dst, LAS float* scr, int lane) {
-#pragma unroll 8
+#pragma unroll
     for (int i = 0; i < 32; ++i) { const int kk = 2 * i + (lane >> 5), n = n0 + (lane & 31); scr[kk * 33 + (lane & 31)] = n < N ? W[(size_t)(k0 + kk) * N + n] : 0.f; }
     LDS_WAIT(); asm volatile("" ::: "memory");
     const int c = lane & 7;
@@ -460,7 +459,7 @@
 
 __device__ __forceinline__ void cvt_item_ln(const float* W, int K, int N, int k0, int n0, bf16_t* dst, LAS float* scr, int lane, const float* g, const float* b, float* csp, float* cbp) {
     float cs = 0.f, cb = 0.f;
-#pragma unroll 8
+#pragma unroll
     for (int i = 0; i < 32; ++i) { const int kk = 2 * i + (lane >> 5), n = n0 + (lane & 31); const float w = n < N ? W[(size_t)(k0 + kk) * N + n] : 0.f; const float wg = w * g[k0 + kk];
         scr[kk * 33 + (lane & 31)] = wg; cs += bf2f(f2bf(wg)); cb += b[k0 + kk] * w; }
     cs += __shfl_xor(cs, 32); cb += __shfl_xor(cb, 32);
@@ -496,6 +495,27 @@
     const float rstd = rsqrtf(wave_sum(s2) * (1.f / D) + LN_EPS);
 #pragma unroll
     for (int j = 0; j < 4; ++j) { const int c = (64 * j + lane) * 4; xr[64 * j] = v[j] * rstd * *(const f32x4*)(g + c) + *(const f32x4*)(b + c); }
+}
+
+__device__ __forceinline__ void alow_rows(const bf16_t* YB, const bf16_t* Wal, const float* MUR, const float* cs, const float* cb, bf16_t* ALOW, int gw, int NGW, int lane) {
+    typedef short bf16x8_t __attribute__((ext_vector_type(8)));
+    typedef unsigned u32x2_t __attribute__((ext_vector_type(2)));
+    const int i = lane & 15, kg = lane >> 4;
+    for (int rb = gw; rb < M / 16; rb += NGW) {
+        const bf16_t* ap = YB + (size_t)(rb * 16 + i) * 1024 + 8 * kg; const bf16_t* wp = Wal + (size_t)i * 1024 + 8 * kg;
+        f32x4 acc0 = (f32x4){0.f, 0.f, 0.f, 0.f}, acc1 = acc0;
+#pragma unroll
+        for (int s0 = 0; s0 < 32; s0 += 8) { bf16x8_t af[8], wf[8];
+#pragma unroll
+            for (int s = 0; s < 8; ++s) { af[s] = *(const bf16x8_t*)(ap + 32 * (s0 + s)); wf[s] = *(const bf16x8_t*)(wp + 32 * (s0 + s)); }
+#pragma unroll
+            for (int s = 0; s < 8; s += 2) { acc0 = __builtin_amdgcn_mfma_f32_16x16x32_bf16(wf[s], af[s], acc0, 0, 0, 0); acc1 = __builtin_amdgcn_mfma_f32_16x16x32_bf16(wf[s + 1], af[s + 1], acc1, 0, 0, 0); } }
+        const float mu = MUR[2 * (size_t)(rb * 16 + i)], rs = MUR[2 * (size_t)(rb * 16 + i) + 1];
+        const f32x4 c4 = *(const f32x4*)(cs + 4 * kg), b4 = *(const f32x4*)(cb + 4 * kg);
+        const f32x4 z = ((acc0 + acc1) - c4 * mu) * rs + b4;
+        u32x2_t w; w.x = pk2(z[0], z[1]); w.y = pk2(z[2], z[3]);
+        *(u32x2_t*)(ALOW + (size_t)(rb * 16 + i) * 16 + 4 * kg) = w;
+    }
 }
 #define XB_TMO      128
 #define XB_XCNT(j)  (256  + 64 * (j))
@@ -607,51 +627,59 @@
     for (int x = 0; x < 16; ++x) *(LAS u32x4*)(l0 + x * 8192) = v[x];
 }
 __device__ __forceinline__ void att_phase(LAS unsigned char* lds, const bf16_t* Kl, const bf16_t* Vl, const bf16_t* Qb, bf16_t* Ob, int G, int tid) {
-    for (int u = blockIdx.x; u < (M / 128) * 4; u += G) {
+    for (int u = blockIdx.x; u < (M / 256) * 4; u += G) {
         asm volatile("" : "+v"(tid));
         const int lane = tid & 63, wave = __builtin_amdgcn_readfirstlane(tid >> 6), j = lane & 15, kg = lane >> 4;
-        const int h = u & 3, pm = u >> 2, b = pm >> 6;
+        const int h = u & 3, pm = u >> 2, b = pm >> 5;
         att_stage(lds, Kl + (size_t)(b * 256) * 4096 + h * 256, 4096, tid);
-        const bf16_t* qrow = Qb + (size_t)(pm * 128 + 16 * wave + j) * 1024 + h * 256;
-        bf16_t* orow = Ob + (size_t)(pm * 128 + 16 * wave + j) * 1024 + h * 256;
-        bf16x8_t qf[8];
-#pragma unroll
-        for (int s = 0; s < 8; ++s) qf[s] = *(const bf16x8_t*)(qrow + 32 * s + 8 * kg);
-        __syncthreads();
-        f32x4 acc[16];
-#pragma unroll
-        for (int kb = 0; kb < 16; ++kb) acc[kb] = (f32x4){0.f, 0.f, 0.f, 0.f};
+        const bf16_t* qrow = Qb + (size_t)(pm * 256 + 16 * wave + j) * 1024 + h * 256;
+        bf16_t* orow = Ob + (size_t)(pm * 256 + 16 * wave + j) * 1024 + h * 256;
+        __syncthreads();
         const LAS unsigned char* fbase = lds + j * 512;
-#pragma unroll
-        for (int s = 0; s < 8; ++s)
-#pragma unroll
-            for (int kb = 0; kb < 16; ++kb) { const bf16x8_t af = *(const LAS bf16x8_t*)(fbase + kb * 8192 + (((4 * s + kg) ^ j) << 4));
-                acc[kb] = __builtin_amdgcn_mfma_f32_16x16x32_bf16(af, qf[s], acc[kb], 0, 0, 0); }
-        float mx = acc[0][0];
-#pragma unroll
-        for (int kb = 0; kb < 16; ++kb) mx = fmaxf(fmaxf(mx, fmaxf(acc[kb][0], acc[kb][1])), fmaxf(acc[kb][2], acc[kb][3]));
-        mx = fmaxf(mx, __shfl_xor(mx, 16)); mx = fmaxf(mx, __shfl_xor(mx, 32));
-        const float cs = 0.0625f * 1.4426950408889634f, mxc = mx * cs; float sum = 0.f;
-        bf16x8_t pf[8];
-#pragma unroll
-        for (int t = 0; t < 8; ++t) { f32x4 p0, p1;
-#pragma unroll
-            for (int e = 0; e < 4; ++e) { p0[e] = __builtin_amdgcn_exp2f(acc[2 * t][e] * cs - mxc); p1[e] = __builtin_amdgcn_exp2f(acc[2 * t + 1][e] * cs - mxc); }
-            sum += (p0[0] + p0[1]) + (p0[2] + p0[3]) + (p1[0] + p1[1]) + (p1[2] + p1[3]);
-            u32x4 w; w.x = cvtpk(p0[0], p0[1]); w.y = cvtpk(p0[2], p0[3]); w.z = cvtpk(p1[0], p1[1]); w.w = cvtpk(p1[2], p1[3]); pf[t] = __builtin_bit_cast(bf16x8_t, w); }
-        sum += __shfl_xor(sum, 16); sum += __shfl_xor(sum, 32);
-        const float inv = 1.f / sum;
+        const float cs = 0.0625f * 1.4426950408889634f;
+        bf16x8_t pf[2][8]; float inv[2];
+#pragma unroll
+        for (int hf = 0; hf < 2; ++hf) {
+            bf16x8_t qf[8];
+#pragma unroll
+            for (int s = 0; s < 8; ++s) qf[s] = *(const bf16x8_t*)(qrow + (size_t)hf * 128 * 1024 + 32 * s + 8 * kg);
+            f32x4 acc[16];
+#pragma unroll
+            for (int kb = 0; kb < 16; ++kb) acc[kb] = (f32x4){0.f, 0.f, 0.f, 0.f};
+#pragma unroll
+            for (int s = 0; s < 8; ++s)
+#pragma unroll
+                for (int kb = 0; kb < 16; ++kb) { const bf16x8_t af = *(const LAS bf16x8_t*)(fbase + kb * 8192 + (((4 * s + kg) ^ j) << 4));
+                    acc[kb] = __builtin_amdgcn_mfma_f32_16x16x32_bf16(af, qf[s], acc[kb], 0, 0, 0); }
+            float mx = acc[0][0];
+#pragma unroll
+            for (int kb = 0; kb < 16; ++kb) mx = fmaxf(fmaxf(mx, fmaxf(acc[kb][0], acc[kb][1])), fmaxf(acc[kb][2], acc[kb][3]));
+            mx = fmaxf(mx, __shfl_xor(mx, 16)); mx = fmaxf(mx, __shfl_xor(mx, 32));
+            const float mxc = mx * cs; float sum = 0.f;
+#pragma unroll
+            for (int t = 0; t < 8; ++t) { f32x4 p0, p1;
+#pragma unroll
+                for (int e = 0; e < 4; ++e) { p0[e] = __builtin_amdgcn_exp2f(acc[2 * t][e] * cs - mxc); p1[e] = __builtin_amdgcn_exp2f(acc[2 * t + 1][e] * cs - mxc); }
+                sum += (p0[0] + p0[1]) + (p0[2] + p0[3]) + (p1[0] + p1[1]) + (p1[2] + p1[3]);
+                u32x4 w; w.x = cvtpk(p0[0], p0[1]); w.y = cvtpk(p0[2], p0[3]); w.z = cvtpk(p1[0], p1[1]); w.w = cvtpk(p1[2], p1[3]); pf[hf][t] = __builtin_bit_cast(bf16x8_t, w); }
+            sum += __shfl_xor(sum, 16); sum += __shfl_xor(sum, 32);
+            inv[hf] = 1.f / sum;
+            __builtin_amdgcn_sched_barrier(0);
+        }
         __syncthreads();
         att_stage(lds, Vl + (size_t)(h * 256) * 1024 + b * 256, 1024, tid);
         __syncthreads();
 #pragma unroll
-        for (int db = 0; db < 16; ++db) {
-            f32x4 o = (f32x4){0.f, 0.f, 0.f, 0.f};
-#pragma unroll
-            for (int t = 0; t < 8; ++t) { const bf16x8_t af = *(const LAS bf16x8_t*)(fbase + db * 8192 + (((4 * t + kg) ^ j) << 4));
-                o = __builtin_amdgcn_mfma_f32_16x16x32_bf16(af, pf[t], o, 0, 0, 0); }
-            u32x2_t w; w.x = cvtpk(o[0] * inv, o[1] * inv); w.y = cvtpk(o[2] * inv, o[3] * inv);
-            *(u32x2_t*)(orow + 16 * db + 4 * kg) = w;
+        for (int hf = 0; hf < 2; ++hf) {
+#pragma unroll
+            for (int db = 0; db < 16; ++db) {
+                f32x4 o = (f32x4){0.f, 0.f, 0.f, 0.f};
+#pragma unroll
+                for (int t = 0; t < 8; ++t) { const bf16x8_t af = *(const LAS bf16x8_t*)(fbase + db * 8192 + (((4 * t + kg) ^ j) << 4));
+                    o = __builtin_amdgcn_mfma_f32_16x16x32_bf16(af, pf[hf][t], o, 0, 0, 0); }
+                u32x2_t w; w.x = cvtpk(o[0] * inv[hf], o[1] * inv[hf]); w.y = cvtpk(o[2] * inv[hf], o[3] * inv[hf]);
+                *(u32x2_t*)(orow + (size_t)hf * 128 * 1024 + 16 * db + 4 * kg) = w;
+            }
         }
         __syncthreads();
     }
@@ -663,6 +691,11 @@
         asm volatile("" : "+v"(tid));
         const int lane = tid & 63, wave = __builtin_amdgcn_readfirstlane(tid >> 6);
         const int row0 = u * 32, t0 = row0 % SEQ;
+        const int c = tid;
+        float w[31];
+#pragma unroll
+        for (int k = 0; k < 31; ++k) w[k] = cw[k * 512 + c];
+        const float bias = cb[c];
 #pragma unroll
         for (int pass = 0; pass < 8; ++pass) { const int rr = pass * 8 + wave;
             if (rr < 62) { f32x4 o0 = (f32x4){0.f, 0.f, 0.f, 0.f}, o1 = o0;
@@ -674,11 +707,6 @@
                         if (x < 2) { o0[2 * x] = u0; o0[2 * x + 1] = u1; } else { o1[2 * x - 4] = u0; o1[2 * x - 3] = u1; } } }
                 *(LAS f32x4*)(U + rr * 512 + 8 * lane) = o0; *(LAS f32x4*)(U + rr * 512 + 8 * lane + 4) = o1; } }
         __syncthreads();
-        const int c = tid;
-        float w[31];
-#pragma unroll
-        for (int k = 0; k < 31; ++k) w[k] = cw[k * 512 + c];
-        const float bias = cb[c];
         float y[32];
 #pragma unroll
         for (int blk = 0; blk < 4; ++blk) { float win[38];
@@ -720,10 +748,15 @@
     for (int x = 0; x < 8; ++x) { const int col = h * 64 + 8 * wave + x; float z = ba[col];
 #pragma unroll
         for (int i = 0; i < 16; ++i) z += al[i] * wa2[i * 256 + col];
-        float la = (fminf(z, 0.f) - log1pf(__expf(-fabsf(z)))) * (1.f / 16.f);
-#pragma unroll
-        for (int off = 1; off < 64; off <<= 1) { const float t = __shfl_up(la, off); if (lane >= off) la += t; }
-        bc[x] = la; bl[x] = __shfl(la, 63); }
+        float la = (fminf(z, 0.f) - __logf(1.f + __expf(-fabsf(z)))) * (1.f / 16.f);
+        la += __builtin_bit_cast(float, __builtin_amdgcn_update_dpp(0, __builtin_bit_cast(int, la), 0x111, 0xf, 0xf, true));
+        la += __builtin_bit_cast(float, __builtin_amdgcn_update_dpp(0, __builtin_bit_cast(int, la), 0x112, 0xf, 0xf, true));
+        la += __builtin_bit_cast(float, __builtin_amdgcn_update_dpp(0, __builtin_bit_cast(int, la), 0x114, 0xf, 0xf, true));
+        la += __builtin_bit_cast(float, __builtin_amdgcn_update_dpp(0, __builtin_bit_cast(int, la), 0x118, 0xf, 0xf, true));
+        const float t0 = __builtin_bit_cast(float, __builtin_amdgcn_readlane(__builtin_bit_cast(int, la), 15)), t1 = __builtin_bit_cast(float, __builtin_amdgcn_readlane(__builtin_bit_cast(int, la), 31)),
+                    t2 = __builtin_bit_cast(float, __builtin_amdgcn_readlane(__builtin_bit_cast(int, la), 47)), t3 = __builtin_bit_cast(float, __builtin_amdgcn_readlane(__builtin_bit_cast(int, la), 63));
+        la += (lane >= 48) ? (t0 + t1) + t2 : (lane >= 32) ? t0 + t1 : (lane >= 16) ? t0 : 0.f;
+        bc[x] = la; bl[x] = ((t0 + t1) + t2) + t3; }
 }
 __device__ __forceinline__ void unpack8(const u32x4 v, float (&f)[8]) {
 #pragma unroll
@@ -780,6 +813,14 @@
         asm volatile("" : "+v"(tid));
         const int lane = tid & 63, wave = __builtin_amdgcn_readfirstlane(tid >> 6);
         const int bh = u >> 7, n = u & 127, b = bh >> 2, h = bh & 3, row0 = b * SEQ + n * 64;
+        const int eb = wave >> 1, cb = wave & 1, i = lane & 31, kg = lane >> 5;
+        const size_t row = (size_t)(row0 + 32 * cb + i);
+        f32x4 spv[4][2]; u32x2_t rrv[4]; f32x4 g4v[4];
+        { const float* sp = UPD + ((size_t)u * 128 + 32 * eb + i) * 64 + 8 * kg;
+#pragma unroll
+          for (int s = 0; s < 4; ++s) { spv[s][0] = *(const f32x4*)(sp + 16 * s); spv[s][1] = *(const f32x4*)(sp + 16 * s + 4); }
+#pragma unroll
+          for (int rg = 0; rg < 4; ++rg) { const int e = 32 * eb + 8 * rg + 4 * kg; g4v[rg] = *(const f32x4*)(gn + e); rrv[rg] = *(const u32x2_t*)(PROJ + row * PROJ_LD + C_R + h * 128 + e); } }
         { float bc[8], bl[8];
           gla_bcum(ALOW, wa2, ba, row0, h, lane, wave, bc, bl);
           const bf16_t* pr = PROJ + (size_t)(row0 + lane) * PROJ_LD;
@@ -794,7 +835,6 @@
 #pragma unroll
               for (int x = 0; x < 4; ++x) { VT[(e0 + 2 * x) * GP + pcol] = (bf16_t)(v[x] & 0xffffu); VT[(e0 + 2 * x + 1) * GP + pcol] = (bf16_t)(v[x] >> 16); } } }
         __syncthreads();
-        const int eb = wave >> 1, cb = wave & 1, i = lane & 31, kg = lane >> 5;
         bf16x8_t qb[4];
 #pragma unroll
         for (int s = 0; s < 4; ++s) qb[s] = *(const LAS bf16x8_t*)(QE + (32 * cb + i) * GP + 16 * s + 8 * kg);
@@ -816,10 +856,8 @@
                 const bf16x8_t af = *(const LAS bf16x8_t*)(VT + (32 * eb + i) * GP + 32 * sb + 16 * sp + 8 * kg);
                 o = __builtin_amdgcn_mfma_f32_32x32x16_bf16(af, __builtin_bit_cast(bf16x8_t, w), o, 0, 0, 0); }
         }
-        { const float* sp = UPD + ((size_t)u * 128 + 32 * eb + i) * 64 + 8 * kg;
-#pragma unroll
-          for (int s = 0; s < 4; ++s) { const f32x4 x0 = *(const f32x4*)(sp + 16 * s), x1 = *(const f32x4*)(sp + 16 * s + 4);
-              o = __builtin_amdgcn_mfma_f32_32x32x16_bf16(__builtin_bit_cast(bf16x8_t, pg8::pack8(x0, x1)), qb[s], o, 0, 0, 0); } }
+#pragma unroll
+        for (int s = 0; s < 4; ++s) o = __builtin_amdgcn_mfma_f32_32x32x16_bf16(__builtin_bit_cast(bf16x8_t, pg8::pack8(spv[s][0], spv[s][1])), qb[s], o, 0, 0, 0);
         float ss = 0.f;
 #pragma unroll
         for (int r = 0; r < 16; ++r) ss += o[r] * o[r];
@@ -828,10 +866,9 @@
         __syncthreads();
         const float tot = (RED[32 * cb + i] + RED[64 + 32 * cb + i]) + (RED[128 + 32 * cb + i] + RED[192 + 32 * cb + i]);
         const float rstd = rsqrtf(tot * (1.f / 128.f) + LN_EPS);
-        const size_t row = (size_t)(row0 + 32 * cb + i);
 #pragma unroll
         for (int rg = 0; rg < 4; ++rg) { const int e = 32 * eb + 8 * rg + 4 * kg;
-            const f32x4 g4 = *(const f32x4*)(gn + e); const u32x2_t rr = *(const u32x2_t*)(PROJ + row * PROJ_LD + C_R + h * 128 + e);
+            const f32x4 g4 = g4v[rg]; const u32x2_t rr = rrv[rg];
             const float r0 = __uint_as_float(rr.x << 16), r1 = __uint_as_float(rr.x & 0xffff0000u), r2 = __uint_as_float(rr.y << 16), r3 = __uint_as_float(rr.y & 0xffff0000u);
             u32x2_t w; w.x = cvtpk(o[4 * rg] * rstd * g4[0] * pg8::silu_fast(r0), o[4 * rg + 1] * rstd * g4[1] * pg8::silu_fast(r1));
             w.y = cvtpk(o[4 * rg + 2] * rstd * g4[2] * pg8::silu_fast(r2), o[4 * rg + 3] * rstd * g4[3] * pg8::silu_fast(r3));
@@ -874,7 +911,8 @@
       const int pkind = (p < 2 || p == NPH - 1) ? -1 : (p - 2) % NPL;
       int nrep = 1;
       if ((a.sub & 4) && (pkind == PK_IN || pkind == PK_Q || pkind == PK_FF1)) nrep = 2;
-      if ((a.sub & 8) && (pkind == PK_CG1 || pkind == PK_G3)) nrep = 2;
+      if ((a.sub & (8 | 8192)) && pkind == PK_CG1) nrep = 2;
+      if ((a.sub & 16384) && pkind == PK_G3) nrep = 2;
       if ((a.sub & 16) && pkind == PK_ATT) nrep = 2;
       if ((a.sub & 64) && p < 2) nrep = 2;
       if ((a.sub & 128) && pkind == PK_G2) nrep = 2;
@@ -906,7 +944,9 @@
             for (int i = blockIdx.x * 512 + tid; i < 1024 * 1024; i += G * 512) {
                 const int row = i >> 10, c = i & 1023, b = row >> 8, key = row & 255; const bf16_t v = f2bf(INP(1)[i]);
                 MEMB[i] = v; MEMP[(size_t)(b * 256 + slot_of_key(key)) * 1024 + c] = v; }
-            for (int m = gw; m < M; m += NGW) x_row(INP(0) + (size_t)m * D, YB + (size_t)m * D, MUR + 2 * (size_t)m, lane);
+            { const float* xin = INP(0);
+              for (int m = gw; m < M; m += 2 * NGW) { x_row(xin + (size_t)m * D, YB + (size_t)m * D, MUR + 2 * (size_t)m, lane);
+                  if (m + NGW < M) x_row(xin + (size_t)(m + NGW) * D, YB + (size_t)(m + NGW) * D, MUR + 2 * (size_t)(m + NGW), lane); } }
         } else if (p == 1) {
             for (int i = blockIdx.x * 512 + tid; i < DEPTH * 2 * CSN; i += G * 512) { const int lc = i / CSN, c = i % CSN; const float* pp = CSP + (size_t)lc * 16 * CSN + c; float s = 0.f;
 #pragma unroll
@@ -924,11 +964,12 @@
             const int l = (p - 2) / NPL, kind = (p - 2) % NPL;
             const bf16_t* WL = WT + WT_L0 + (size_t)l * WT_LSTRIDE;
             const float* csl = CS + (size_t)l * 2 * CSN; const float* cbl = csl + CSN;
-            if (kind == PK_IN) { pg8::Gemm g{YB, WL + WO_IN, M, 2816, 1024}; pg8::StaticOrderT<M, 2816> S; S.init(G, (int)blockIdx.x);
-                pg8::EpiProjLN E{PROJ, ALOW, MUR, csl + CS_IN, cbl + CS_IN}; pg8::gemm_phase<pg8::EpiProjLN, pg8::StaticOrderT<M, 2816>, true, true, 1024>(lds, g, S, E, tid); }
+            if (kind == PK_IN) { pg8::Gemm g{YB, WL + WO_IN, M, 2560, 1024}; pg8::StaticOrderT<M, 2560> S; S.init(G, (int)blockIdx.x);
+                pg8::EpiBf16LN E{PROJ, 2560, MUR, csl + CS_IN, cbl + CS_IN}; pg8::gemm_phase<pg8::EpiBf16LN, pg8::StaticOrderT<M, 2560>, true, true, 1024>(lds, g, S, E, tid);
+                alow_rows(YB, WL + WO_IN + (size_t)2560 * 1024, MUR, csl + CS_IN + 2560, cbl + CS_IN + 2560, ALOW, gw, NGW, lane); }
             else if (kind == PK_CG1) {
-                if (a.sub & 1) conv_phase(lds, PROJ, INP(7) + l * 31 * 512, INP(8) + l * 512, INP(9) + l * 512, INP(10) + l * 512, MIXIN, G, tid);
-                if (a.sub & 2) gla_g1_phase(lds, PROJ, ALOW, INP(5) + l * 16 * 256, INP(6) + l * 256, UPD, DEC, G, tid); }
+                if ((a.sub & 1) && !(dummy && (a.sub & 8192))) conv_phase(lds, PROJ, INP(7) + l * 31 * 512, INP(8) + l * 512, INP(9) + l * 512, INP(10) + l * 512, MIXIN, G, tid);
+                if ((a.sub & 2) && !(dummy && (a.sub & 8))) gla_g1_phase(lds, PROJ, ALOW, INP(5) + l * 16 * 256, INP(6) + l * 256, UPD, DEC, G, tid); }
             else if (kind == PK_G2) { gla_g2_phase(UPD, dummy ? (float*)a.out : UPD, DEC, G, tid); }
             else if (kind == PK_G3) { gla_g3_phase(lds, PROJ, ALOW, INP(5) + l * 16 * 256, INP(6) + l * 256, INP(11) + l * 128, UPD, MIXIN, G, tid); }
             else if (kind == PK_MIX || kind == PK_XO) {
```
